# Kernel optimization log

Measured on AMD Instinct MI355X. Metric: run time of the kernel, lower is better.

## Reference

```python
"""Two-layer hybrid decoder trunk (parallel gated mixers + causal ConvFFN).

Inputs:
  x          (BATCH, SEQ, D_MODEL) float32 residual stream
  positions  (BATCH, SEQ) int32 absolute token positions (used by rotary)
  per-layer parameters stacked on a leading DEPTH axis, plus final_norm (D_MODEL,)
Output: (BATCH, SEQ, D_MODEL) float32.

Each layer:
  h = RMSNorm(x); one combined projection h @ w_in whose columns are partitioned into
  NSA (q, three K/V pairs, branch gates), FoX (q, k, v, forget logits), MLA (q latent,
  kv latent, decoupled rotary key) and three per-channel merge-gate slabs.
  Mixers A (NSA), B (FoX), C (MLA) run in parallel, each branch output is projected to
  D_MODEL, merged as sum_i sigmoid(gate_i) * branch_i, then one output projection.
  x += mixer(h); x += ConvFFN(RMSNorm(x)). Final RMSNorm.
"""
import jax, jax.numpy as jnp
from jax import lax
import numpy as np

D_MODEL = 1024
BATCH = 8
SEQ = 4096
DEPTH = 2

HEAD_DIM = 64
ROPE_THETA = 500000.0
PARTIAL_ROT = HEAD_DIM // 4
NORM_EPS = 1e-6
Q_BLOCK = 128

NSA_HEADS = 8
NSA_GROUPS = 2
NSA_REP = NSA_HEADS // NSA_GROUPS
CMP_LEN = 32
CMP_STRIDE = 16
CMP_HID = 4 * HEAD_DIM
SLC_LEN = 64
SLC_TOPK = 16
WIN = 512
NSA_Q_BLOCK = 32

FOX_HEADS = 8

MLA_HEADS = 8
MLA_Q_LORA = 384
MLA_KV_LORA = 256
MLA_NOPE = 64
MLA_ROPE = 32
MLA_V = 64

D_FF = 2816
CONV_W = 3

NSA_W = NSA_HEADS * HEAD_DIM
NSA_KV_W = NSA_GROUPS * HEAD_DIM
FOX_W = FOX_HEADS * HEAD_DIM
MLA_W = MLA_HEADS * MLA_V

IN_SIZES = (
    NSA_W,
    6 * NSA_KV_W,
    3 * NSA_HEADS,
    3 * FOX_W,
    FOX_HEADS,
    MLA_Q_LORA,
    MLA_KV_LORA,
    MLA_ROPE,
    3 * D_MODEL,
)
N_IN = NSA_W + 6 * NSA_KV_W + 3 * NSA_HEADS + 3 * FOX_W + FOX_HEADS + MLA_Q_LORA + MLA_KV_LORA + MLA_ROPE + 3 * D_MODEL


def rms_norm(x, g):
    xf = x.astype(jnp.float32)
    y = xf * lax.rsqrt(jnp.mean(xf * xf, axis=-1, keepdims=True) + NORM_EPS)
    return (y * g.astype(jnp.float32)).astype(x.dtype)


def rotary(x, positions, rot_dim):
    """Rotate-half rotary on the first rot_dim dims of x (B, S, ..., d)."""
    half = rot_dim // 2
    inv_freq = ROPE_THETA ** (-jnp.arange(half, dtype=jnp.float32) / half)
    ang = positions.astype(jnp.float32)[..., None] * inv_freq
    ang = ang.reshape(ang.shape[:2] + (1,) * (x.ndim - 3) + (half,))
    cos, sin = jnp.cos(ang), jnp.sin(ang)
    xr = x[..., :rot_dim].astype(jnp.float32)
    x1, x2 = xr[..., :half], xr[..., half:]
    rot = jnp.concatenate([x1 * cos - x2 * sin, x2 * cos + x1 * sin], axis=-1).astype(x.dtype)
    return jnp.concatenate([rot, x[..., rot_dim:]], axis=-1)


def masked_softmax(s, mask):
    """float32 softmax over the last axis; rows with no visible key give zeros."""
    s = jnp.where(mask, s.astype(jnp.float32), -jnp.inf)
    m = jnp.max(s, axis=-1, keepdims=True)
    m = jnp.where(jnp.isfinite(m), m, 0.0)
    p = jnp.exp(s - m)
    return p / jnp.maximum(jnp.sum(p, axis=-1, keepdims=True), 1e-30)


def causal_attention_blocked(q, k, v, scale, log_decay=None):
    """Dense causal softmax attention swept over 128-query blocks.
    q, k: (B, S, H, dk); v: (B, S, H, dv); log_decay: (B, S, H) cumulative sum of log f
    (FoX bias F_t - F_s), or None."""
    B, S, H, _ = q.shape
    dv = v.shape[-1]
    k_pos = jnp.arange(S)
    F = None if log_decay is None else jnp.transpose(log_decay, (0, 2, 1))

    def block(i):
        t0 = i * Q_BLOCK
        qb = lax.dynamic_slice_in_dim(q, t0, Q_BLOCK, axis=1)
        s = jnp.einsum('bqhd,bshd->bhqs', qb, k).astype(jnp.float32) * scale
        if F is not None:
            fq = lax.dynamic_slice_in_dim(F, t0, Q_BLOCK, axis=2)
            s = s + fq[..., None] - F[:, :, None, :]
        q_pos = t0 + jnp.arange(Q_BLOCK)
        p = masked_softmax(s, k_pos[None, :] <= q_pos[:, None])
        return jnp.einsum('bhqs,bshd->bqhd', p.astype(v.dtype), v)

    out = lax.map(block, jnp.arange(S // Q_BLOCK))
    return jnp.moveaxis(out, 0, 1).reshape(B, S, H, dv)


def nsa_mixer(q, kv, gate_logits, positions, pe_k, w1_k, w2_k, pe_v, w1_v, w2_v):
    """Native sparse attention: compressed + gathered top-k blocks + sliding window."""
    B, S, _ = q.shape
    G, R, Dh = NSA_GROUPS, NSA_REP, HEAD_DIM
    scale = Dh ** -0.5
    q = q.reshape(B, S, G, R, Dh)
    k_cmp, v_cmp, k_slc, v_slc, k_win, v_win = [t.reshape(B, S, G, Dh) for t in jnp.split(kv, 6, axis=-1)]

    n_cmp = (S - CMP_LEN) // CMP_STRIDE + 1
    blk_idx = CMP_STRIDE * np.arange(n_cmp)[:, None] + np.arange(CMP_LEN)[None, :]

    def compress(t, pe, w1, w2):
        blocks = t[:, blk_idx] + pe[:, None, :]
        blocks = jnp.transpose(blocks, (0, 1, 3, 2, 4)).reshape(B, n_cmp, G, CMP_LEN * Dh)
        return jax.nn.gelu(blocks @ w1) @ w2

    kc = compress(k_cmp, pe_k, w1_k, w2_k)
    vc = compress(v_cmp, pe_v, w1_v, w2_v)
    t_np = np.arange(S)
    cmp_end = CMP_STRIDE * np.arange(n_cmp) + CMP_LEN - 1
    s_cmp = jnp.einsum('bsgrd,bngd->bgrsn', q, kc).astype(jnp.float32) * scale
    p_cmp = masked_softmax(s_cmp, cmp_end[None, :] <= t_np[:, None])
    o_cmp = jnp.einsum('bgrsn,bngd->bsgrd', p_cmp.astype(vc.dtype), vc)

    n_slc = S // SLC_LEN
    c0 = CMP_STRIDE * np.arange(n_cmp)[:, None]
    s0 = SLC_LEN * np.arange(n_slc)[None, :]
    overlap = np.clip(np.minimum(c0 + CMP_LEN, s0 + SLC_LEN) - np.maximum(c0, s0), 0, None) / CMP_LEN
    imp = jnp.einsum('bgrsn,nj->bgsj', p_cmp, jnp.asarray(overlap, jnp.float32))
    cur = t_np // SLC_LEN
    j = np.arange(n_slc)
    forced = (j[None, :] == 0) | (j[None, :] == cur[:, None]) | (j[None, :] == cur[:, None] - 1)
    future = j[None, :] > cur[:, None]
    imp = jnp.where(forced, 1e9, jnp.where(future, -1e9, imp))
    n_top = min(SLC_TOPK, n_slc)
    _, sel = lax.top_k(imp, n_top)

    q_r = rotary(q, positions, PARTIAL_ROT)
    k_slc = rotary(k_slc, positions, PARTIAL_ROT)
    k_win = rotary(k_win, positions, PARTIAL_ROT)
    k_slc_b = jnp.transpose(k_slc.reshape(B, n_slc, SLC_LEN, G, Dh), (0, 3, 1, 2, 4))
    v_slc_b = jnp.transpose(v_slc.reshape(B, n_slc, SLC_LEN, G, Dh), (0, 3, 1, 2, 4))
    pad = ((0, 0), (WIN, 0), (0, 0), (0, 0))
    k_win_p = jnp.pad(k_win, pad)
    v_win_p = jnp.pad(v_win, pad)
    b_ix = jnp.arange(B)[:, None, None, None]
    g_ix = jnp.arange(G)[None, :, None, None]
    QB = NSA_Q_BLOCK

    def block(i):
        t0 = i * QB
        qb = lax.dynamic_slice_in_dim(q_r, t0, QB, axis=1)
        tq = t0 + jnp.arange(QB)
        idx = lax.dynamic_slice_in_dim(sel, t0, QB, axis=2)
        kg = k_slc_b[b_ix, g_ix, idx]
        vg = v_slc_b[b_ix, g_ix, idx]
        s = jnp.einsum('bqgrd,bgqnld->bgrqnl', qb, kg).astype(jnp.float32) * scale
        s_pos = idx[..., None] * SLC_LEN + jnp.arange(SLC_LEN)
        m_sel = (s_pos <= tq[None, None, :, None, None]).reshape(B, G, 1, QB, n_top * SLC_LEN)
        p = masked_softmax(s.reshape(B, G, R, QB, n_top * SLC_LEN), m_sel)
        o_s = jnp.einsum('bgrqk,bgqkd->bqgrd', p.astype(vg.dtype), vg.reshape(B, G, QB, n_top * SLC_LEN, Dh))
        kw = lax.dynamic_slice_in_dim(k_win_p, t0, QB + WIN, axis=1)
        vw = lax.dynamic_slice_in_dim(v_win_p, t0, QB + WIN, axis=1)
        s_w = jnp.einsum('bqgrd,bkgd->bgrqk', qb, kw).astype(jnp.float32) * scale
        kpos = t0 - WIN + jnp.arange(QB + WIN)
        diff = tq[:, None] - kpos[None, :]
        m_win = (kpos[None, :] >= 0) & (diff >= 0) & (diff < WIN)
        p_w = masked_softmax(s_w, m_win)
        o_w = jnp.einsum('bgrqk,bkgd->bqgrd', p_w.astype(vw.dtype), vw)
        return o_s, o_w

    o_slc, o_win = lax.map(block, jnp.arange(S // QB))
    o_slc = jnp.moveaxis(o_slc, 0, 1).reshape(B, S, G, R, Dh)
    o_win = jnp.moveaxis(o_win, 0, 1).reshape(B, S, G, R, Dh)
    g = jax.nn.sigmoid(gate_logits.astype(jnp.float32)).astype(q.dtype).reshape(B, S, G, R, 3)
    o = g[..., 0:1] * o_cmp + g[..., 1:2] * o_slc + g[..., 2:3] * o_win
    return o.reshape(B, S, NSA_W)


def fox_mixer(qkv, f_logits, b_forget):
    """Forgetting attention: softmax logits + sum_{s<j<=t} log sigmoid(w_f x_j + b_f)."""
    B, S, _ = qkv.shape
    q, k, v = [t.reshape(B, S, FOX_HEADS, HEAD_DIM) for t in jnp.split(qkv, 3, axis=-1)]
    log_f = jax.nn.log_sigmoid(f_logits.astype(jnp.float32) + b_forget.astype(jnp.float32))
    F = jnp.cumsum(log_f, axis=1)
    o = causal_attention_blocked(q, k, v, HEAD_DIM ** -0.5, F)
    return o.reshape(B, S, FOX_W)


def mla_mixer(c_q, c_kv, k_rope, positions, q_norm, w_uq, kv_norm, w_ukv):
    """Multi-head latent attention with low-rank q / kv latents and decoupled rotary key."""
    B, S, _ = c_q.shape
    H = MLA_HEADS
    q = (rms_norm(c_q, q_norm) @ w_uq).reshape(B, S, H, MLA_NOPE + MLA_ROPE)
    kv = (rms_norm(c_kv, kv_norm) @ w_ukv).reshape(B, S, H, MLA_NOPE + MLA_V)
    q_nope, q_pe = q[..., :MLA_NOPE], rotary(q[..., MLA_NOPE:], positions, MLA_ROPE)
    k_nope, v = kv[..., :MLA_NOPE], kv[..., MLA_NOPE:]
    k_pe = rotary(k_rope, positions, MLA_ROPE)
    qf = jnp.concatenate([q_nope, q_pe], axis=-1)
    kf = jnp.concatenate([k_nope, jnp.broadcast_to(k_pe[:, :, None, :], (B, S, H, MLA_ROPE))], axis=-1)
    o = causal_attention_blocked(qf, kf, v, (MLA_NOPE + MLA_ROPE) ** -0.5)
    return o.reshape(B, S, MLA_W)


def hybrid_mixer(x, positions, norm, w_in, b_forget, pe_k, w1_k, w2_k, pe_v, w1_v, w2_v,
                 q_norm, w_uq, kv_norm, w_ukv, w_br_nsa, w_br_fox, w_br_mla, w_out):
    B, S, D = x.shape
    h = rms_norm(x, norm)
    proj = h @ w_in
    (nsa_q, nsa_kv, nsa_g, fox_qkv, fox_f, mla_cq, mla_ckv, mla_kr, merge_g) = jnp.split(
        proj, np.cumsum(IN_SIZES)[:-1].tolist(), axis=-1)
    o_nsa = nsa_mixer(nsa_q, nsa_kv, nsa_g, positions, pe_k, w1_k, w2_k, pe_v, w1_v, w2_v)
    o_fox = fox_mixer(fox_qkv, fox_f, b_forget)
    o_mla = mla_mixer(mla_cq, mla_ckv, mla_kr, positions, q_norm, w_uq, kv_norm, w_ukv)
    gates = jax.nn.sigmoid(merge_g.astype(jnp.float32)).astype(x.dtype).reshape(B, S, 3, D)
    merged = (gates[:, :, 0] * (o_nsa @ w_br_nsa)
              + gates[:, :, 1] * (o_fox @ w_br_fox)
              + gates[:, :, 2] * (o_mla @ w_br_mla))
    return merged @ w_out


def conv_ffn(x, norm, w_up, conv_w, conv_b, w_down):
    """Gated MLP with a causal depthwise conv (width 3) on the activation path."""
    S = x.shape[1]
    h = rms_norm(x, norm)
    u, v = jnp.split(h @ w_up, 2, axis=-1)
    up = jnp.pad(u, ((0, 0), (CONV_W - 1, 0), (0, 0)))
    uc = sum(conv_w[k] * up[:, k:k + S] for k in range(CONV_W)) + conv_b
    return (jax.nn.silu(uc) * v) @ w_down


def setup_inputs(seed: int = 0) -> dict:
    key = jax.random.key(seed)
    ks = jax.random.split(key, 32)
    f32 = jnp.float32
    L = DEPTH

    def nrm(i, shape, scale):
        return jax.random.normal(ks[i], shape, f32) * scale

    x = nrm(0, (BATCH, SEQ, D_MODEL), 1.0)
    positions = (jax.random.randint(ks[1], (BATCH, 1), 0, 1024, dtype=jnp.int32)
                 + jnp.arange(SEQ, dtype=jnp.int32)[None, :])
    return {
        "x": x,
        "positions": positions,
        "mix_norm": 1.0 + nrm(2, (L, D_MODEL), 0.02),
        "w_in": nrm(3, (L, D_MODEL, N_IN), D_MODEL ** -0.5),
        "b_forget": jax.random.uniform(ks[4], (L, FOX_HEADS), f32, 2.0, 6.0),
        "cmp_pe_k": nrm(5, (L, CMP_LEN, HEAD_DIM), 0.1),
        "cmp_w1_k": nrm(6, (L, CMP_LEN * HEAD_DIM, CMP_HID), (CMP_LEN * HEAD_DIM) ** -0.5),
        "cmp_w2_k": nrm(7, (L, CMP_HID, HEAD_DIM), CMP_HID ** -0.5),
        "cmp_pe_v": nrm(8, (L, CMP_LEN, HEAD_DIM), 0.1),
        "cmp_w1_v": nrm(9, (L, CMP_LEN * HEAD_DIM, CMP_HID), (CMP_LEN * HEAD_DIM) ** -0.5),
        "cmp_w2_v": nrm(10, (L, CMP_HID, HEAD_DIM), CMP_HID ** -0.5),
        "mla_q_norm": 1.0 + nrm(11, (L, MLA_Q_LORA), 0.02),
        "mla_w_uq": nrm(12, (L, MLA_Q_LORA, MLA_HEADS * (MLA_NOPE + MLA_ROPE)), MLA_Q_LORA ** -0.5),
        "mla_kv_norm": 1.0 + nrm(13, (L, MLA_KV_LORA), 0.02),
        "mla_w_ukv": nrm(14, (L, MLA_KV_LORA, MLA_HEADS * (MLA_NOPE + MLA_V)), MLA_KV_LORA ** -0.5),
        "w_br_nsa": nrm(15, (L, NSA_W, D_MODEL), NSA_W ** -0.5),
        "w_br_fox": nrm(16, (L, FOX_W, D_MODEL), FOX_W ** -0.5),
        "w_br_mla": nrm(17, (L, MLA_W, D_MODEL), MLA_W ** -0.5),
        "w_out": nrm(18, (L, D_MODEL, D_MODEL), D_MODEL ** -0.5),
        "ffn_norm": 1.0 + nrm(19, (L, D_MODEL), 0.02),
        "w_up": nrm(20, (L, D_MODEL, 2 * D_FF), D_MODEL ** -0.5),
        "conv_w": nrm(21, (L, CONV_W, D_FF), CONV_W ** -0.5),
        "conv_b": nrm(22, (L, D_FF), 0.02),
        "w_down": nrm(23, (L, D_FF, D_MODEL), D_FF ** -0.5),
        "final_norm": 1.0 + nrm(24, (D_MODEL,), 0.02),
    }


def reference(x, positions, mix_norm, w_in, b_forget, cmp_pe_k, cmp_w1_k, cmp_w2_k,
              cmp_pe_v, cmp_w1_v, cmp_w2_v, mla_q_norm, mla_w_uq, mla_kv_norm, mla_w_ukv,
              w_br_nsa, w_br_fox, w_br_mla, w_out, ffn_norm, w_up, conv_w, conv_b, w_down,
              final_norm):
    h = x
    for l in range(DEPTH):
        h = h + hybrid_mixer(h, positions, mix_norm[l], w_in[l], b_forget[l],
                             cmp_pe_k[l], cmp_w1_k[l], cmp_w2_k[l],
                             cmp_pe_v[l], cmp_w1_v[l], cmp_w2_v[l],
                             mla_q_norm[l], mla_w_uq[l], mla_kv_norm[l], mla_w_ukv[l],
                             w_br_nsa[l], w_br_fox[l], w_br_mla[l], w_out[l])
        h = h + conv_ffn(h, ffn_norm[l], w_up[l], conv_w[l], conv_b[l], w_down[l])
    return rms_norm(h, final_norm)
```

## Files before the change

kernel.hip:

```cpp
#include <hip/hip_runtime.h>
#include <hip/hip_cooperative_groups.h>
#include <stdint.h>
#include <stdio.h>
#include <type_traits>
namespace cg = cooperative_groups;

#ifndef ONE_LAUNCH
#define ONE_LAUNCH 1
#endif

#define DI __device__ __forceinline__
typedef unsigned short bf16_t;
typedef short bf16x8 __attribute__((ext_vector_type(8)));
typedef float f32x4 __attribute__((ext_vector_type(4)));
typedef float f32x16 __attribute__((ext_vector_type(16)));
typedef float f32x2 __attribute__((ext_vector_type(2)));
typedef __bf16 bfx2 __attribute__((ext_vector_type(2)));
typedef unsigned u32x4 __attribute__((ext_vector_type(4)));
typedef unsigned u32x2 __attribute__((ext_vector_type(2)));
typedef unsigned long long u64;

constexpr int T_ = 32768, S_ = 4096, NB_ = 8, D_ = 1024, DFF_ = 2816, NIN_ = 6592;
constexpr float EPS_ = 1e-6f;
constexpr float LOG2E_ = 1.4426950408889634f;
constexpr float QS64_ = 0.125f * LOG2E_;
constexpr float QS96_ = 0.10206207261596577f * LOG2E_;

constexpr size_t W_IN = 0;
constexpr size_t W_G = W_IN + (size_t)3584 * 1024;
constexpr size_t W_1K = W_G + (size_t)3072 * 1024;
constexpr size_t W_1V = W_1K + (size_t)256 * 2048;
constexpr size_t W_2K = W_1V + (size_t)256 * 2048;
constexpr size_t W_2V = W_2K + (size_t)64 * 256;
constexpr size_t W_UQ = W_2V + (size_t)64 * 256;
constexpr size_t W_UKV = W_UQ + (size_t)768 * 384;
constexpr size_t W_BN = W_UKV + (size_t)1024 * 256;
constexpr size_t W_BF = W_BN + (size_t)1024 * 512;
constexpr size_t W_BM = W_BF + (size_t)1024 * 512;
constexpr size_t W_OUT = W_BM + (size_t)1024 * 512;
constexpr size_t W_UP = W_OUT + (size_t)1024 * 1024;
constexpr size_t W_DN = W_UP + (size_t)5632 * 1024;
constexpr size_t W_LAYER = W_DN + (size_t)1024 * 2816;

constexpr size_t al256(size_t x) { return (x + 255) & ~(size_t)255; }
constexpr size_t O_BAR = 0;
constexpr size_t O_W = 16384;
constexpr size_t O_BIAS1 = al256(O_W + 2 * W_LAYER * 2);
constexpr size_t O_ROPE8 = al256(O_BIAS1 + 2 * 2 * 256 * 4);
constexpr size_t O_ROPE16 = al256(O_ROPE8 + (size_t)T_ * 16 * 4);
constexpr size_t O_XG = al256(O_ROPE16 + (size_t)T_ * 32 * 4);
constexpr size_t O_SSQ = al256(O_XG + (size_t)T_ * 1024 * 2);
constexpr size_t O_CSSQ = al256(O_SSQ + (size_t)T_ * 16 * 4);
constexpr size_t O_NSAQ = al256(O_CSSQ + (size_t)T_ * 16 * 4);
constexpr size_t O_KVCMP = O_NSAQ + (size_t)T_ * 512 * 2;
constexpr size_t O_KSLC = O_KVCMP + (size_t)T_ * 256 * 2;
constexpr size_t O_KWIN = O_KSLC + (size_t)T_ * 128 * 2;
constexpr size_t O_MERGED = O_NSAQ;
constexpr size_t O_VSLCT = O_KWIN + (size_t)T_ * 128 * 2;
constexpr size_t O_VWINT = O_VSLCT + (size_t)T_ * 128 * 2;
constexpr size_t O_FOXQ = O_VWINT + (size_t)T_ * 128 * 2;
constexpr size_t O_FOXK = O_FOXQ + (size_t)T_ * 512 * 2;
constexpr size_t O_FOXVT = O_FOXK + (size_t)T_ * 512 * 2;
constexpr size_t O_MLAQ = O_FOXVT + (size_t)T_ * 512 * 2;
constexpr size_t O_MLAKN = O_MLAQ + (size_t)T_ * 768 * 2;
constexpr size_t O_ACT = O_FOXQ;
constexpr size_t O_MLAVT = O_MLAKN + (size_t)T_ * 512 * 2;
constexpr size_t O_MLAKPE = O_MLAVT + (size_t)T_ * 512 * 2;
constexpr size_t O_ONSA = O_MLAKPE + (size_t)T_ * 32 * 2;
constexpr size_t O_CQ = O_ONSA;
constexpr size_t O_CKV = O_CQ + (size_t)T_ * 384 * 2;
constexpr size_t O_CEND = O_CKV + (size_t)T_ * 256 * 2;
constexpr size_t O_GATES = al256(O_CEND > O_ONSA + (size_t)T_ * 512 * 2 ? O_CEND : O_ONSA + (size_t)T_ * 512 * 2);
constexpr size_t O_LOGF = al256(O_GATES + (size_t)T_ * 24 * 4);
constexpr size_t O_F2 = al256(O_LOGF + (size_t)T_ * 8 * 4);
constexpr size_t O_KCP = al256(O_F2 + (size_t)T_ * 8 * 4);
constexpr size_t O_SEL = al256(O_KCP + (size_t)2 * 2 * 4096 * 64 * 4);
constexpr size_t O_END = al256(O_SEL + (size_t)NB_ * 2 * S_ * 8);

struct Params {
  const float* x; const int* pos; const float* mix_norm; const float* w_in; const float* b_forget;
  const float* pe_k; const float* w1_k; const float* w2_k; const float* pe_v; const float* w1_v; const float* w2_v;
  const float* q_norm; const float* w_uq; const float* kv_norm; const float* w_ukv;
  const float* wbr_nsa; const float* wbr_fox; const float* wbr_mla; const float* w_out;
  const float* ffn_norm; const float* w_up; const float* conv_w; const float* conv_b; const float* w_down; const float* final_norm;
  float* out; unsigned char* ws;
};

constexpr int SMEM_BYTES = 73728;

DI int TIDX() { int t = (int)threadIdx.x; asm volatile("" : "+v"(t)); return t; }
DI unsigned pk2(float lo, float hi) { f32x2 v = {lo, hi}; return __builtin_bit_cast(unsigned, __builtin_convertvector(v, bfx2)); }
DI bf16_t f2bf(float x) { return (bf16_t)(pk2(x, 0.f) & 0xffffu); }
DI float bf2f(bf16_t h) { return __uint_as_float(((unsigned)h) << 16); }
DI float sigmoidf_(float x) { return 1.f / (1.f + __expf(-x)); }
DI float gelu_tanh(float x) { const float u = 0.7978845608028654f * (x + 0.044715f * x * x * x); return x / (1.f + __expf(-2.f * u)); }
DI float ex2(float x) { return __builtin_amdgcn_exp2f(x); }
DI f32x16 mfma32(bf16x8 a, bf16x8 b, f32x16 c) { return __builtin_amdgcn_mfma_f32_32x32x16_bf16(a, b, c, 0, 0, 0); }
DI f32x4 mfma16(bf16x8 a, bf16x8 b, f32x4 c) { return __builtin_amdgcn_mfma_f32_16x16x32_bf16(a, b, c, 0, 0, 0); }
DI float rstd_from16(const float* p, float inv_n) {
  const f32x4 a = *(const f32x4*)p, b = *(const f32x4*)(p + 4), c = *(const f32x4*)(p + 8), d = *(const f32x4*)(p + 12);
  const float s = ((a[0] + a[1]) + (a[2] + a[3])) + ((b[0] + b[1]) + (b[2] + b[3])) + ((c[0] + c[1]) + (c[2] + c[3])) + ((d[0] + d[1]) + (d[2] + d[3]));
  return rsqrtf(s * inv_n + EPS_);
}

constexpr int LDT = 72;
template <int NJ> struct GemmLds { static constexpr int BN = 32 * NJ; static constexpr int A_ELEMS = 128 * LDT, B_ELEMS = BN * LDT, STAGE = A_ELEMS + B_ELEMS; };

template <int NJ, bool SWAP, class AP, class BP>
DI void gemm_main(f32x4 (&acc)[4][NJ], const AP& ap, int a_kstep, const BP& bp, int b_kstep, int nk, bf16_t* smem) {
  typedef GemmLds<NJ> L;
  constexpr int CB = L::BN / 32;
  const int tid = TIDX(), lane = tid & 63, wid = tid >> 6, wm = wid >> 1, wn = wid & 1, l15 = lane & 15, quad = lane >> 4;
  unsigned pa[4], pb[CB]; bool oka[4];
#pragma unroll
  for (int i = 0; i < 4; ++i) { const int c = tid + 256 * i; pa[i] = ap(c >> 3) + (c & 7) * 8; oka[i] = ap.ok(c >> 3); }
#pragma unroll
  for (int i = 0; i < CB; ++i) { const int c = tid + 256 * i; pb[i] = bp(c >> 3) + (c & 7) * 8; }
  u32x4 ra[2][4], rb[2][CB];
  auto gload = [&](int kt, auto setc) {
    constexpr int st = decltype(setc)::value;
    const bf16_t* ab = ap.base + (size_t)kt * a_kstep; const bf16_t* bb = bp.base + (size_t)kt * b_kstep;
#pragma unroll
    for (int i = 0; i < 4; ++i) ra[st][i] = *(const u32x4*)(ab + pa[i]);
#pragma unroll
    for (int i = 0; i < CB; ++i) rb[st][i] = *(const u32x4*)(bb + pb[i]);
  };
  auto sstore = [&](int buf, auto setc) {
    constexpr int st = decltype(setc)::value;
    bf16_t* As = smem + buf * L::STAGE; bf16_t* Bs = As + L::A_ELEMS;
#pragma unroll
    for (int i = 0; i < 4; ++i) { const int c = tid + 256 * i; *(u32x4*)(As + (c >> 3) * LDT + (c & 7) * 8) = oka[i] ? ra[st][i] : (u32x4){0u, 0u, 0u, 0u}; }
#pragma unroll
    for (int i = 0; i < CB; ++i) { const int c = tid + 256 * i; *(u32x4*)(Bs + (c >> 3) * LDT + (c & 7) * 8) = rb[st][i]; }
  };
  auto compute = [&](int buf) {
    const bf16_t* As = smem + buf * L::STAGE + (wm * 64 + l15) * LDT + quad * 8;
    const bf16_t* Bs = smem + buf * L::STAGE + L::A_ELEMS + (wn * 16 * NJ + l15) * LDT + quad * 8;
#pragma unroll
    for (int ks = 0; ks < 2; ++ks) {
      bf16x8 a[4];
#pragma unroll
      for (int i = 0; i < 4; ++i) a[i] = *(const bf16x8*)(As + i * 16 * LDT + ks * 32);
#pragma unroll
      for (int j = 0; j < NJ; ++j) {
        const bf16x8 b = *(const bf16x8*)(Bs + j * 16 * LDT + ks * 32);
#pragma unroll
        for (int i = 0; i < 4; ++i) acc[i][j] = SWAP ? mfma16(b, a[i], acc[i][j]) : mfma16(a[i], b, acc[i][j]);
      }
    }
  };
  typedef std::integral_constant<int, 0> S0; typedef std::integral_constant<int, 1> S1;
  gload(0, S0{}); gload(1, S1{});
  sstore(0, S0{}); __syncthreads();
  for (int kt = 0; kt < nk; kt += 2) {
    if (kt + 2 < nk) gload(kt + 2, S0{});
    __builtin_amdgcn_sched_barrier(0);
    compute(0);
    sstore(1, S1{});
    __syncthreads();
    if (kt + 3 < nk) gload(kt + 3, S1{});
    __builtin_amdgcn_sched_barrier(0);
    compute(1);
    if (kt + 2 < nk) sstore(0, S0{});
    __syncthreads();
  }
}
template <int NJ> DI void zero_acc(f32x4 (&acc)[4][NJ]) {
#pragma unroll
  for (int i = 0; i < 4; ++i)
#pragma unroll
    for (int j = 0; j < NJ; ++j) acc[i][j] = (f32x4){0.f, 0.f, 0.f, 0.f};
}
struct RowPtr { const bf16_t* base; size_t ld; DI unsigned operator()(int r) const { return (unsigned)r * (unsigned)ld; } DI bool ok(int) const { return true; } };


template <class F> DI void xcd_tiles(int MPX, int NT, F&& body) {
  const int xcd = blockIdx.x & 7, slot = blockIdx.x >> 3, nslots = gridDim.x >> 3, total = MPX * NT;
  for (int li = slot; li < total; li += nslots) {
    const int mg = li / (8 * NT), rem = li - mg * 8 * NT;
    const int gsz = (MPX - mg * 8) < 8 ? (MPX - mg * 8) : 8;
    const int tn = rem / gsz, mi = rem - tn * gsz;
    body(xcd * MPX + mg * 8 + mi, tn);
  }
}
DI int map_col(int map, int n) {
  if (map == 0) return n;
  if (map == 1) {
    if (n < 1280) return n;
    if (n < 2816) return 1304 + (n - 1280);
    if (n < 3200) return 2848 + (n - 2816);
    if (n < 3456) return 3232 + (n - 3200);
    const int c = n - 3456;
    if (c < 24) return 1280 + c;
    if (c < 32) return 2840 + (c - 24);
    if (c < 64) return 3488 + (c - 32);
    return -1;
  }
  if (map == 2) { const int j = n >> 7, c = n & 127; return c < 64 ? j * 64 + c : DFF_ + j * 64 + (c - 64); }
  if (map == 3) { return n < 512 ? (n >> 6) * 128 + (n & 63) : ((n - 512) >> 6) * 128 + 64 + ((n - 512) & 63); }
  return n;
}
struct WJob { const float* src; const float* scale; bf16_t* dst; int K, N, ld, map, off; };
DI void prep_weight_tile(const WJob& j, int tile, float* lds) {
  const int ntn = j.N >> 6, tk = tile / ntn, tn = tile % ntn, tid = TIDX();
  const int n = tn * 64 + (tid & 63); const int sc = map_col(j.map, n);
#pragma unroll 4
  for (int i = 0; i < 16; ++i) {
    const int kk = (tid >> 6) + 4 * i, k = tk * 64 + kk;
    float v = sc >= 0 ? j.src[(size_t)k * j.ld + j.off + sc] : 0.f;
    if (j.scale) v *= j.scale[k];
    lds[kk * 65 + (tid & 63)] = v;
  }
  __syncthreads();
  const int nn = tid >> 2, k0 = (tid & 3) * 16;
  unsigned w[8];
#pragma unroll
  for (int e = 0; e < 8; ++e) w[e] = pk2(lds[(k0 + 2 * e) * 65 + nn], lds[(k0 + 2 * e + 1) * 65 + nn]);
  bf16_t* d = j.dst + (size_t)(tn * 64 + nn) * j.K + tk * 64 + k0;
  *(u32x4*)d = (u32x4){w[0], w[1], w[2], w[3]}; *(u32x4*)(d + 8) = (u32x4){w[4], w[5], w[6], w[7]};
  __syncthreads();
}
DI WJob get_wjob(const Params& p, int layer, int id) {
  bf16_t* wl = (bf16_t*)(p.ws + O_W) + (size_t)layer * W_LAYER; WJob j; j.scale = nullptr; j.map = 0; j.off = 0;
  switch (id) {
    case 0: j.src = p.w_in + (size_t)layer * 1024 * NIN_; j.dst = wl + W_IN; j.K = 1024; j.N = 3584; j.ld = NIN_; j.map = 1; break;
    case 1: j.src = p.w_in + (size_t)layer * 1024 * NIN_; j.dst = wl + W_G; j.K = 1024; j.N = 3072; j.ld = NIN_; j.off = 3520; break;
    case 2: j.src = p.w1_k + (size_t)layer * 2048 * 256; j.dst = wl + W_1K; j.K = 2048; j.N = 256; j.ld = 256; break;
    case 3: j.src = p.w1_v + (size_t)layer * 2048 * 256; j.dst = wl + W_1V; j.K = 2048; j.N = 256; j.ld = 256; break;
    case 4: j.src = p.w2_k + (size_t)layer * 256 * 64; j.dst = wl + W_2K; j.K = 256; j.N = 64; j.ld = 64; break;
    case 5: j.src = p.w2_v + (size_t)layer * 256 * 64; j.dst = wl + W_2V; j.K = 256; j.N = 64; j.ld = 64; break;
    case 6: j.src = p.w_uq + (size_t)layer * 384 * 768; j.dst = wl + W_UQ; j.K = 384; j.N = 768; j.ld = 768; j.scale = p.q_norm + layer * 384; break;
    case 7: j.src = p.w_ukv + (size_t)layer * 256 * 1024; j.dst = wl + W_UKV; j.K = 256; j.N = 1024; j.ld = 1024; j.scale = p.kv_norm + layer * 256; j.map = 3; break;
    case 8: j.src = p.wbr_nsa + (size_t)layer * 512 * 1024; j.dst = wl + W_BN; j.K = 512; j.N = 1024; j.ld = 1024; break;
    case 9: j.src = p.wbr_fox + (size_t)layer * 512 * 1024; j.dst = wl + W_BF; j.K = 512; j.N = 1024; j.ld = 1024; break;
    case 10: j.src = p.wbr_mla + (size_t)layer * 512 * 1024; j.dst = wl + W_BM; j.K = 512; j.N = 1024; j.ld = 1024; break;
    case 11: j.src = p.w_out + (size_t)layer * 1024 * 1024; j.dst = wl + W_OUT; j.K = 1024; j.N = 1024; j.ld = 1024; break;
    case 12: j.src = p.w_up + (size_t)layer * 1024 * 5632; j.dst = wl + W_UP; j.K = 1024; j.N = 5632; j.ld = 5632; j.map = 2; break;
    default: j.src = p.w_down + (size_t)layer * 2816 * 1024; j.dst = wl + W_DN; j.K = 2816; j.N = 1024; j.ld = 1024; break;
  }
  return j;
}
constexpr int WTILES_LAYER = (int)(W_LAYER / 4096);
constexpr int P0_XITEMS = T_ / 32;
constexpr int P0_ROPE_ITEMS = T_ / 256;
constexpr int P0_ITEMS = 2 * WTILES_LAYER + 4 + P0_ROPE_ITEMS + P0_XITEMS;

DI void xg_rows(const float* x, const float* g, bf16_t* xg, float* ssq, int row0) {
  const int lane = TIDX() & 63, wid = TIDX() >> 6;
  for (int rr = 0; rr < 8; ++rr) {
    const int t = row0 + wid * 8 + rr; const float* xr = x + (size_t)t * D_; float s = 0.f;
#pragma unroll
    for (int c = 0; c < 4; ++c) {
      const int k = c * 256 + lane * 4; const f32x4 v = *(const f32x4*)(xr + k), gv = *(const f32x4*)(g + k);
      s += v[0] * v[0] + v[1] * v[1] + v[2] * v[2] + v[3] * v[3];
      *(u32x2*)(xg + (size_t)t * D_ + k) = (u32x2){pk2(v[0] * gv[0], v[1] * gv[1]), pk2(v[2] * gv[2], v[3] * gv[3])};
    }
#pragma unroll
    for (int o = 32; o >= 1; o >>= 1) s += __shfl_xor(s, o);
    if (lane < 16) ssq[(size_t)t * 16 + lane] = lane == 0 ? s : 0.f;
  }
}
DI void phase_prep(const Params& p, unsigned char* smem) {
  for (int it = blockIdx.x; it < P0_ITEMS; it += gridDim.x) {
    int i = it;
    if (i < 2 * WTILES_LAYER) {
      const int layer = i / WTILES_LAYER; int t = i % WTILES_LAYER; int id = 0;
      for (;; ++id) { const WJob j = get_wjob(p, layer, id); const int nt = (j.K >> 6) * (j.N >> 6); if (t < nt) { prep_weight_tile(j, t, (float*)smem); break; } t -= nt; }
      continue;
    }
    i -= 2 * WTILES_LAYER;
    if (i < 4) {
      const int layer = i >> 1, kv = i & 1, c = TIDX();
      const float* pe = (kv ? p.pe_v : p.pe_k) + (size_t)layer * 2048; const float* w1 = (kv ? p.w1_v : p.w1_k) + (size_t)layer * 2048 * 256;
      float s = 0.f;
      for (int kk = 0; kk < 2048; ++kk) s += pe[kk] * w1[(size_t)kk * 256 + c];
      ((float*)(p.ws + O_BIAS1))[(layer * 2 + kv) * 256 + c] = s;
      continue;
    }
    i -= 4;
    if (i < P0_ROPE_ITEMS) {
      const int t = i * 256 + TIDX(); const float fp = (float)p.pos[t];
      float* r8 = (float*)(p.ws + O_ROPE8) + (size_t)t * 16; float* r16 = (float*)(p.ws + O_ROPE16) + (size_t)t * 32;
      for (int f = 0; f < 24; ++f) {
        const int half = f < 8 ? 8 : 16, idx = f < 8 ? f : f - 8;
        const float inv = exp2f(-(float)idx / (float)half * 18.931568569324174f);
        const float ang = fp * inv;
        const double rev = (double)ang * 0.15915494309189535; const float fr = (float)(rev - floor(rev));
        const float sn = __builtin_amdgcn_sinf(fr), cs = __builtin_amdgcn_cosf(fr);
        if (f < 8) { r8[2 * idx] = cs; r8[2 * idx + 1] = sn; } else { r16[2 * idx] = cs; r16[2 * idx + 1] = sn; }
      }
      continue;
    }
    i -= P0_ROPE_ITEMS;
    xg_rows(p.x, p.mix_norm, (bf16_t*)(p.ws + O_XG), (float*)(p.ws + O_SSQ), i * 32);
  }
}

template <bool SWAP> DI void inproj_tile(const Params& p, int layer, int tm, int tn, bf16_t* smem) {
  const bf16_t* wl = (const bf16_t*)(p.ws + O_W) + (size_t)layer * W_LAYER;
  f32x4 acc[4][4]; zero_acc<4>(acc);
  RowPtr ap{(const bf16_t*)(p.ws + O_XG) + (size_t)tm * 128 * D_, (size_t)D_}, bp{wl + W_IN + (size_t)tn * 128 * D_, (size_t)D_};
  gemm_main<4, SWAP>(acc, ap, 64, bp, 64, 16, smem);
  const int lane = TIDX() & 63, wid = TIDX() >> 6, wm = wid >> 1, wn = wid & 1, l15 = lane & 15, quad = lane >> 4;
  const float* ssq = (const float*)(p.ws + O_SSQ);
  if constexpr (!SWAP) {
    bf16_t* dst; int hh;
    if (tn == 7) { dst = (bf16_t*)(p.ws + O_VSLCT); hh = 2; } else if (tn == 9) { dst = (bf16_t*)(p.ws + O_VWINT); hh = 2; } else { dst = (bf16_t*)(p.ws + O_FOXVT); hh = 8; }
    const int hbase = (tn >= 18 ? (tn - 18) * 2 : 0) + wn;
#pragma unroll
    for (int i = 0; i < 4; ++i) {
      const int t0 = tm * 128 + wm * 64 + i * 16 + quad * 4; const int b = t0 >> 12, s = t0 & 4095;
      float rs[4];
#pragma unroll
      for (int r = 0; r < 4; ++r) rs[r] = rstd_from16(ssq + (size_t)(t0 + r) * 16, 1.f / 1024.f);
#pragma unroll
      for (int j = 0; j < 4; ++j) {
        const int d = j * 16 + l15;
        *(u32x2*)(dst + ((size_t)(b * hh + hbase) * 64 + d) * S_ + s) = (u32x2){pk2(acc[i][j][0] * rs[0], acc[i][j][1] * rs[1]), pk2(acc[i][j][2] * rs[2], acc[i][j][3] * rs[3])};
      }
    }
    return;
  } else {
#pragma unroll
    for (int i = 0; i < 4; ++i) {
      const int t = tm * 128 + wm * 64 + i * 16 + l15; const float rs = rstd_from16(ssq + (size_t)t * 16, 1.f / 1024.f);
      const int cw = wn * 64 + quad * 4;
      if (tn < 4 || (tn >= 10 && tn < 14)) {
        bf16_t* dst = (bf16_t*)(p.ws + (tn < 4 ? O_NSAQ : O_FOXQ)) + (size_t)t * 512 + (tn < 4 ? tn : tn - 10) * 128 + cw; const float sc = rs * QS64_;
#pragma unroll
        for (int j = 0; j < 4; ++j) *(u32x2*)(dst + j * 16) = (u32x2){pk2(acc[i][j][0] * sc, acc[i][j][1] * sc), pk2(acc[i][j][2] * sc, acc[i][j][3] * sc)};
      } else if (tn == 4 || tn == 5) {
        bf16_t* dst = (bf16_t*)(p.ws + O_KVCMP) + (size_t)t * 256 + (tn - 4) * 128 + cw;
#pragma unroll
        for (int j = 0; j < 4; ++j) *(u32x2*)(dst + j * 16) = (u32x2){pk2(acc[i][j][0] * rs, acc[i][j][1] * rs), pk2(acc[i][j][2] * rs, acc[i][j][3] * rs)};
      } else if (tn == 6 || tn == 8) {
        bf16_t* dst = (bf16_t*)(p.ws + (tn == 6 ? O_KSLC : O_KWIN)) + (size_t)t * 128 + cw;
        const float* rp = (const float*)(p.ws + O_ROPE8) + (size_t)t * 16 + (quad & 1) * 8;
        float v[4], o[4];
#pragma unroll
        for (int r = 0; r < 4; ++r) { v[r] = acc[i][0][r] * rs; o[r] = __shfl_xor(v[r], 32); }
#pragma unroll
        for (int r = 0; r < 4; ++r) { const float cs = rp[2 * r], sn = rp[2 * r + 1]; v[r] = quad < 2 ? v[r] * cs - o[r] * sn : v[r] * cs + o[r] * sn; }
        *(u32x2*)(dst) = (u32x2){pk2(v[0], v[1]), pk2(v[2], v[3])};
#pragma unroll
        for (int j = 1; j < 4; ++j) *(u32x2*)(dst + j * 16) = (u32x2){pk2(acc[i][j][0] * rs, acc[i][j][1] * rs), pk2(acc[i][j][2] * rs, acc[i][j][3] * rs)};
      } else if (tn >= 14 && tn < 18) {
        bf16_t* dst = (bf16_t*)(p.ws + O_FOXK) + (size_t)t * 512 + (tn - 14) * 128 + cw;
#pragma unroll
        for (int j = 0; j < 4; ++j) *(u32x2*)(dst + j * 16) = (u32x2){pk2(acc[i][j][0] * rs, acc[i][j][1] * rs), pk2(acc[i][j][2] * rs, acc[i][j][3] * rs)};
      } else if (tn >= 22 && tn < 27) {
        const bool isq = tn < 25; const int ct = isq ? tn - 22 : tn - 25;
        bf16_t* dst = isq ? (bf16_t*)(p.ws + O_CQ) + (size_t)t * 384 + ct * 128 + cw : (bf16_t*)(p.ws + O_CKV) + (size_t)t * 256 + ct * 128 + cw;
        float s = 0.f;
#pragma unroll
        for (int j = 0; j < 4; ++j) {
          const float a0 = acc[i][j][0] * rs, a1 = acc[i][j][1] * rs, a2 = acc[i][j][2] * rs, a3 = acc[i][j][3] * rs;
          s += a0 * a0 + a1 * a1 + a2 * a2 + a3 * a3;
          *(u32x2*)(dst + j * 16) = (u32x2){pk2(a0, a1), pk2(a2, a3)};
        }
        s += __shfl_xor(s, 16); s += __shfl_xor(s, 32);
        if (quad == 0) ((float*)(p.ws + O_CSSQ))[(size_t)t * 16 + (isq ? 0 : 8) + ct * 2 + wn] = s;
      } else if (tn == 27) {
        if (wn == 0) {
          float* gt = (float*)(p.ws + O_GATES) + (size_t)t * 24; float* lf = (float*)(p.ws + O_LOGF) + (size_t)t * 8;
#pragma unroll
          for (int r = 0; r < 4; ++r) gt[quad * 4 + r] = sigmoidf_(acc[i][0][r] * rs);
          if (quad < 2) {
#pragma unroll
            for (int r = 0; r < 4; ++r) gt[16 + quad * 4 + r] = sigmoidf_(acc[i][1][r] * rs);
          } else {
#pragma unroll
            for (int r = 0; r < 4; ++r) { const int h = (quad - 2) * 4 + r; const float xx = acc[i][1][r] * rs + p.b_forget[layer * 8 + h]; lf[h] = fminf(xx, 0.f) - log1pf(__expf(-fabsf(xx))); }
          }
          const float* rp = (const float*)(p.ws + O_ROPE16) + (size_t)t * 32 + quad * 8; float o1[4], o2[4];
#pragma unroll
          for (int r = 0; r < 4; ++r) { const float cs = rp[2 * r], sn = rp[2 * r + 1], x1 = acc[i][2][r] * rs, x2 = acc[i][3][r] * rs; o1[r] = x1 * cs - x2 * sn; o2[r] = x2 * cs + x1 * sn; }
          bf16_t* kp = (bf16_t*)(p.ws + O_MLAKPE) + (size_t)t * 32 + quad * 4;
          *(u32x2*)kp = (u32x2){pk2(o1[0], o1[1]), pk2(o1[2], o1[3])}; *(u32x2*)(kp + 16) = (u32x2){pk2(o2[0], o2[1]), pk2(o2[2], o2[3])};
        }
      }
    }
  }
}
constexpr int PA_ITEMS = 256 * 28;
DI void phase_inproj(const Params& p, int layer, unsigned char* smem) {
  xcd_tiles(32, 28, [&](int tm, int tn) {
    const bool vt = (tn == 7 || tn == 9 || (tn >= 18 && tn < 22));
    if (vt) inproj_tile<false>(p, layer, tm, tn, (bf16_t*)smem); else inproj_tile<true>(p, layer, tm, tn, (bf16_t*)smem);
  });
}

template <bool SWAP> DI void mlaup_tile(const Params& p, int layer, int tm, int tn, bf16_t* smem) {
  const bf16_t* wl = (const bf16_t*)(p.ws + O_W) + (size_t)layer * W_LAYER;
  f32x4 acc[4][4]; zero_acc<4>(acc);
  const bool isq = tn < 6; const int K = isq ? 384 : 256;
  RowPtr ap{isq ? (const bf16_t*)(p.ws + O_CQ) + (size_t)tm * 128 * 384 : (const bf16_t*)(p.ws + O_CKV) + (size_t)tm * 128 * 256, (size_t)K};
  RowPtr bp{isq ? wl + W_UQ + (size_t)tn * 128 * 384 : wl + W_UKV + (size_t)(tn - 6) * 128 * 256, (size_t)K};
  gemm_main<4, SWAP>(acc, ap, 64, bp, 64, K / 64, smem);
  const int lane = TIDX() & 63, wid = TIDX() >> 6, wm = wid >> 1, wn = wid & 1, l15 = lane & 15, quad = lane >> 4;
  const float* cssq = (const float*)(p.ws + O_CSSQ);
  if constexpr (!SWAP) {
    bf16_t* dst = (bf16_t*)(p.ws + O_MLAVT); const int h = (tn - 10) * 2 + wn;
#pragma unroll
    for (int i = 0; i < 4; ++i) {
      const int t0 = tm * 128 + wm * 64 + i * 16 + quad * 4; const int b = t0 >> 12, s = t0 & 4095; float rs[4];
#pragma unroll
      for (int r = 0; r < 4; ++r) { const float* c = cssq + (size_t)(t0 + r) * 16 + 8; rs[r] = rsqrtf((c[0] + c[1] + c[2] + c[3]) * (1.f / 256.f) + EPS_); }
#pragma unroll
      for (int j = 0; j < 4; ++j) {
        const int d = j * 16 + l15;
        *(u32x2*)(dst + ((size_t)(b * 8 + h) * 64 + d) * S_ + s) = (u32x2){pk2(acc[i][j][0] * rs[0], acc[i][j][1] * rs[1]), pk2(acc[i][j][2] * rs[2], acc[i][j][3] * rs[3])};
      }
    }
  } else {
#pragma unroll
    for (int i = 0; i < 4; ++i) {
      const int t = tm * 128 + wm * 64 + i * 16 + l15; const float* c = cssq + (size_t)t * 16;
      if (isq) {
        const float rs = rsqrtf((c[0] + c[1] + c[2] + c[3] + c[4] + c[5]) * (1.f / 384.f) + EPS_) * QS96_;
        const int n0 = tn * 128 + wn * 64; bf16_t* dst = (bf16_t*)(p.ws + O_MLAQ) + (size_t)t * 768 + n0 + quad * 4;
        const float* rp = (const float*)(p.ws + O_ROPE16) + (size_t)t * 32 + quad * 8;
#pragma unroll
        for (int j = 0; j < 4; ++j) {
          const int c0 = (n0 + j * 16) % 96;
          if (c0 < 64) { *(u32x2*)(dst + j * 16) = (u32x2){pk2(acc[i][j][0] * rs, acc[i][j][1] * rs), pk2(acc[i][j][2] * rs, acc[i][j][3] * rs)}; }
          else if (c0 == 64 && j < 3) {
            float o1[4], o2[4];
#pragma unroll
            for (int r = 0; r < 4; ++r) { const float cs = rp[2 * r], sn = rp[2 * r + 1], x1 = acc[i][j][r] * rs, x2 = acc[i][j < 3 ? j + 1 : j][r] * rs; o1[r] = x1 * cs - x2 * sn; o2[r] = x2 * cs + x1 * sn; }
            *(u32x2*)(dst + j * 16) = (u32x2){pk2(o1[0], o1[1]), pk2(o1[2], o1[3])}; *(u32x2*)(dst + j * 16 + 16) = (u32x2){pk2(o2[0], o2[1]), pk2(o2[2], o2[3])};
          }
        }
      } else {
        const float rs = rsqrtf((c[8] + c[9] + c[10] + c[11]) * (1.f / 256.f) + EPS_);
        bf16_t* dst = (bf16_t*)(p.ws + O_MLAKN) + (size_t)t * 512 + (tn - 6) * 128 + wn * 64 + quad * 4;
#pragma unroll
        for (int j = 0; j < 4; ++j) *(u32x2*)(dst + j * 16) = (u32x2){pk2(acc[i][j][0] * rs, acc[i][j][1] * rs), pk2(acc[i][j][2] * rs, acc[i][j][3] * rs)};
      }
    }
  }
}
struct CmpRowPtr { const bf16_t* base; int r0;
  DI unsigned operator()(int r) const { int R = r0 + r; if (R >= 4080) R = 0; const int b = R / 510, rem = R - b * 510, n = rem >> 1, g = rem & 1; return (unsigned)(b * S_ + 16 * n) * 256u + g * 64; }
  DI bool ok(int r) const { return r0 + r < 4080; } };
DI void compress_item(const Params& p, int layer, int item, bf16_t* smem) {
  const int kv = item >> 6, nh = (item >> 5) & 1, tm = item & 31;
  const bf16_t* wl = (const bf16_t*)(p.ws + O_W) + (size_t)layer * W_LAYER;
  f32x4 acc[4][4]; zero_acc<4>(acc);
  CmpRowPtr ap{(const bf16_t*)(p.ws + O_KVCMP) + kv * 128, tm * 128};
  RowPtr bp{wl + (kv ? W_1V : W_1K) + (size_t)nh * 128 * 2048, (size_t)2048};
  gemm_main<4, true>(acc, ap, 256, bp, 64, 32, smem);
  const int lane = TIDX() & 63, wid = TIDX() >> 6, wm = wid >> 1, wn = wid & 1, l15 = lane & 15, quad = lane >> 4;
  constexpr int LDH = 136; bf16_t* H = smem;
  const float* b1 = (const float*)(p.ws + O_BIAS1) + (layer * 2 + kv) * 256 + nh * 128;
#pragma unroll
  for (int i = 0; i < 4; ++i)
#pragma unroll
    for (int j = 0; j < 4; ++j) {
      const int row = wm * 64 + i * 16 + l15, col = wn * 64 + j * 16 + quad * 4; const f32x4 bv = *(const f32x4*)(b1 + col);
      *(u32x2*)(H + row * LDH + col) = (u32x2){pk2(gelu_tanh(acc[i][j][0] + bv[0]), gelu_tanh(acc[i][j][1] + bv[1])), pk2(gelu_tanh(acc[i][j][2] + bv[2]), gelu_tanh(acc[i][j][3] + bv[3]))};
    }
  __syncthreads();
  f32x4 a2[2][4];
#pragma unroll
  for (int i = 0; i < 2; ++i)
#pragma unroll
    for (int j = 0; j < 4; ++j) a2[i][j] = (f32x4){0.f, 0.f, 0.f, 0.f};
  const bf16_t* w2 = wl + (kv ? W_2V : W_2K) + nh * 128;
#pragma unroll
  for (int ks = 0; ks < 4; ++ks) {
    bf16x8 a[2], b[4];
#pragma unroll
    for (int i = 0; i < 2; ++i) a[i] = *(const bf16x8*)(H + (wid * 32 + i * 16 + l15) * LDH + ks * 32 + quad * 8);
#pragma unroll
    for (int j = 0; j < 4; ++j) b[j] = *(const bf16x8*)(w2 + (size_t)(j * 16 + l15) * 256 + ks * 32 + quad * 8);
#pragma unroll
    for (int i = 0; i < 2; ++i)
#pragma unroll
      for (int j = 0; j < 4; ++j) a2[i][j] = mfma16(a[i], b[j], a2[i][j]);
  }
  float* kcp = (float*)(p.ws + O_KCP) + (size_t)(kv * 2 + nh) * 4096 * 64;
#pragma unroll
  for (int i = 0; i < 2; ++i)
#pragma unroll
    for (int j = 0; j < 4; ++j)
#pragma unroll
      for (int r = 0; r < 4; ++r) { const int R = tm * 128 + wid * 32 + i * 16 + quad * 4 + r; kcp[(size_t)R * 64 + j * 16 + l15] = a2[i][j][r]; }
  __syncthreads();
}
DI void foxscan_item(const Params& p, int item, float* lds) {
  const int b = item >> 3, h = item & 7, tid = TIDX();
  const float* lf = (const float*)(p.ws + O_LOGF) + (size_t)b * S_ * 8 + h; float v[16]; float s = 0.f;
#pragma unroll
  for (int i = 0; i < 16; ++i) { s += lf[(size_t)(tid * 16 + i) * 8]; v[i] = s; }
  lds[tid] = s; __syncthreads();
  float off = 0.f;
  for (int i = 0; i < tid; ++i) off += lds[i];
  float* F2 = (float*)(p.ws + O_F2) + (size_t)(b * 8 + h) * S_ + tid * 16;
#pragma unroll
  for (int i = 0; i < 16; ++i) F2[i] = -(off + v[i]) * LOG2E_;
  __syncthreads();
}
constexpr int PB_ITEMS = 128 + 64 + 256 * 14;
DI void phase_b(const Params& p, int layer, unsigned char* smem) {
  for (int it = blockIdx.x; it < 192; it += gridDim.x) {
    if (it < 128) compress_item(p, layer, it, (bf16_t*)smem);
    else foxscan_item(p, it - 128, (float*)smem);
  }
  xcd_tiles(32, 14, [&](int tm, int tn) { if (tn >= 10) mlaup_tile<false>(p, layer, tm, tn, (bf16_t*)smem); else mlaup_tile<true>(p, layer, tm, tn, (bf16_t*)smem); });
}

constexpr int KC_LD = 72, VC_LD = 264;
DI void cmp_item(const Params& p, int item, unsigned char* smem_) {
  const int b = item >> 7, g = (item >> 6) & 1, tt = item & 63, t0 = tt * 64;
  const int tid = TIDX(), lane = tid & 63, wid = tid >> 6, l15 = lane & 15, quad = lane >> 4;
  bf16_t* kcs = (bf16_t*)smem_;
  bf16_t* vcs = kcs + 256 * KC_LD;
  float* imps = (float*)smem_;
  const int nmax = (t0 + 32) >> 4;
  const int nsub = t0 == 0 && false ? 0 : ((nmax >> 4) + 1);
  {
    const float* k0 = (const float*)(p.ws + O_KCP), *k1 = k0 + (size_t)4096 * 64, *v0 = k0 + (size_t)2 * 4096 * 64, *v1 = k0 + (size_t)3 * 4096 * 64;
    const int nrows = ((nsub + 1) & ~1) * 16;
    for (int e = tid; e < nrows * 16; e += 256) {
      const int n = e >> 4, d4 = (e & 15) * 4;
      f32x4 kk = {0.f, 0.f, 0.f, 0.f}, vv = {0.f, 0.f, 0.f, 0.f};
      if (n < 255) { const size_t R = (size_t)(b * 510 + n * 2 + g) * 64 + d4; kk = *(const f32x4*)(k0 + R) + *(const f32x4*)(k1 + R); vv = *(const f32x4*)(v0 + R) + *(const f32x4*)(v1 + R); }
      *(u32x2*)(kcs + n * KC_LD + d4) = (u32x2){pk2(kk[0], kk[1]), pk2(kk[2], kk[3])};
#pragma unroll
      for (int r = 0; r < 4; ++r) vcs[(d4 + r) * VC_LD + n] = f2bf(vv[r]);
    }
  }
  __syncthreads();
  const int tq = t0 + wid * 16 + l15;
  const size_t trow = (size_t)b * S_ + tq;
  float impa[16], p3a[16];
#pragma unroll
  for (int s = 0; s < 16; ++s) { impa[s] = 0.f; p3a[s] = 0.f; }
  const float* gts = (const float*)(p.ws + O_GATES) + trow * 24;
#pragma unroll 1
  for (int r4 = 0; r4 < 4; ++r4) {
    const int head = g * 4 + r4;
    const bf16_t* qp = (const bf16_t*)(p.ws + O_NSAQ) + trow * 512 + head * 64 + quad * 8;
    const bf16x8 q0 = *(const bf16x8*)qp, q1 = *(const bf16x8*)(qp + 32);
    auto score = [&](int s) -> f32x4 {
      const bf16_t* kr = kcs + (s * 16 + l15) * KC_LD + quad * 8;
      f32x4 a = {0.f, 0.f, 0.f, 0.f};
      a = mfma16(*(const bf16x8*)kr, q0, a); a = mfma16(*(const bf16x8*)(kr + 32), q1, a);
#pragma unroll
      for (int r = 0; r < 4; ++r) { const int n = s * 16 + quad * 4 + r; a[r] = (16 * n + 31 <= tq) ? a[r] : -INFINITY; }
      return a;
    };
    float mx = -INFINITY;
#pragma unroll 1
    for (int s = 0; s < nsub; ++s) { const f32x4 a = score(s); mx = fmaxf(mx, fmaxf(fmaxf(a[0], a[1]), fmaxf(a[2], a[3]))); }
    mx = fmaxf(mx, __shfl_xor(mx, 16)); mx = fmaxf(mx, __shfl_xor(mx, 32));
    if (mx == -INFINITY) mx = 0.f;
    float sum = 0.f;
#pragma unroll 1
    for (int s = 0; s < nsub; ++s) { const f32x4 a = score(s); sum += (ex2(a[0] - mx) + ex2(a[1] - mx)) + (ex2(a[2] - mx) + ex2(a[3] - mx)); }
    sum += __shfl_xor(sum, 16); sum += __shfl_xor(sum, 32);
    const float inv = 1.f / fmaxf(sum, 1e-30f);
    f32x4 oacc[4];
#pragma unroll
    for (int j = 0; j < 4; ++j) oacc[j] = (f32x4){0.f, 0.f, 0.f, 0.f};
#pragma unroll
    for (int c = 0; c < 8; ++c) {
      asm volatile("" ::: "memory");
      if (2 * c < nsub) {
        f32x4 pa = score(2 * c), pb = {-INFINITY, -INFINITY, -INFINITY, -INFINITY};
        if (2 * c + 1 < nsub) pb = score(2 * c + 1);
#pragma unroll
        for (int r = 0; r < 4; ++r) { pa[r] = ex2(pa[r] - mx) * inv; pb[r] = ex2(pb[r] - mx) * inv; }
        impa[2 * c] += pa[0] + pa[1] + pa[2] + 0.5f * pa[3]; p3a[2 * c] += pa[3];
        impa[2 * c + 1] += pb[0] + pb[1] + pb[2] + 0.5f * pb[3]; p3a[2 * c + 1] += pb[3];
        const u32x4 pw = {pk2(pa[0], pa[1]), pk2(pa[2], pa[3]), pk2(pb[0], pb[1]), pk2(pb[2], pb[3])};
        const bf16x8 pf = __builtin_bit_cast(bf16x8, pw);
#pragma unroll
        for (int j = 0; j < 4; ++j) {
          const bf16_t* vr = vcs + (j * 16 + l15) * VC_LD + c * 32 + quad * 4;
          const u32x2 lo = *(const u32x2*)vr, hi = *(const u32x2*)(vr + 16);
          const u32x4 vw = {lo[0], lo[1], hi[0], hi[1]};
          oacc[j] = mfma16(__builtin_bit_cast(bf16x8, vw), pf, oacc[j]);
        }
      }
    }
    const float g0 = gts[head * 3 + 0];
    bf16_t* op = (bf16_t*)(p.ws + O_ONSA) + trow * 512 + head * 64 + quad * 4;
#pragma unroll
    for (int j = 0; j < 4; ++j) *(u32x2*)(op + j * 16) = (u32x2){pk2(oacc[j][0] * g0, oacc[j][1] * g0), pk2(oacc[j][2] * g0, oacc[j][3] * g0)};
  }
  __syncthreads();
  float* myimp = imps + wid * 1024 + l15 * 64;
  const int cur = tq >> 6;
#pragma unroll
  for (int s = 0; s < 16; ++s) {
    const float up = __shfl(p3a[s], (lane + 48) & 63);
    const float up0 = s ? __shfl(p3a[s ? s - 1 : 0], (lane + 48) & 63) : 0.f;
    const float prev = quad ? up : up0;
    float v = impa[s] + 0.5f * prev;
    const int j = 4 * s + quad;
    if (j == 0 || j == cur || j == cur - 1) v = 1e9f; else if (j > cur) v = -1e9f;
    myimp[j] = v;
  }
  __syncthreads();
  u64* sel = (u64*)(p.ws + O_SEL) + (size_t)(b * 2 + g) * S_ + t0 + wid * 16;
#pragma unroll 1
  for (int q = 0; q < 16; ++q) {
    const float mine = imps[wid * 1024 + q * 64 + lane]; int rank = 0;
#pragma unroll
    for (int i = 0; i < 64; ++i) { const float v = __uint_as_float(__builtin_amdgcn_readlane(__float_as_uint(mine), i)); rank += (v > mine || (v == mine && i < lane)) ? 1 : 0; }
    const u64 m = __ballot(rank < 16);
    if (lane == 0) sel[q] = m;
  }
  __syncthreads();
}
constexpr int PC_ITEMS = NB_ * 2 * 64;
DI void phase_c(const Params& p, unsigned char* smem) { for (int it = blockIdx.x; it < PC_ITEMS; it += gridDim.x) cmp_item(p, it, smem); }

enum { M_FOX = 0, M_MLA = 1, M_WIN = 2, M_SLC = 3 };
template <int MODE> struct ACfg { static constexpr int DQK = MODE == M_MLA ? 96 : 64, KLD = DQK + 8, KCH = DQK / 8 * 64 / 256, K_ELEMS = 64 * KLD, V_ELEMS = 64 * 72, STAGE = K_ELEMS + V_ELEMS + 128; };
struct AState { f32x16 o[2]; float m, l; };

template <int MODE>
DI void flash_pass(AState& st, const bf16x8* qf, u64 tmask, u64 wmask,
                   const bf16_t* kbase, size_t kld, const bf16_t* kpe, const bf16_t* vtbase, const float* fbias,
                   int tq, u64 mysel, bf16_t* smem) {
  typedef ACfg<MODE> C;
  const int tid = TIDX(), lane = tid & 63, l31 = lane & 31, half = lane >> 5;
  u32x4 rk[C::KCH], rv[2]; float rf = 0.f;
  auto gload = [&](int j) {
    const int k0 = j * 64;
#pragma unroll
    for (int i = 0; i < C::KCH; ++i) {
      const int c = tid + 256 * i;
      if constexpr (MODE == M_MLA) { const int key = c / 12, dc = c % 12; rk[i] = dc < 8 ? *(const u32x4*)(kbase + (size_t)(k0 + key) * kld + dc * 8) : *(const u32x4*)(kpe + (size_t)(k0 + key) * 32 + (dc - 8) * 8); }
      else { const int key = c >> 3, dc = c & 7; rk[i] = *(const u32x4*)(kbase + (size_t)(k0 + key) * kld + dc * 8); }
    }
#pragma unroll
    for (int i = 0; i < 2; ++i) { const int c = tid + 256 * i, d = c >> 3, kc = c & 7; rv[i] = *(const u32x4*)(vtbase + (size_t)d * S_ + k0 + kc * 8); }
    if constexpr (MODE == M_FOX) { if (tid < 64) rf = fbias[k0 + tid]; }
  };
  auto sstore = [&](int buf) {
    bf16_t* Ks = smem + buf * C::STAGE; bf16_t* Vs = Ks + C::K_ELEMS;
#pragma unroll
    for (int i = 0; i < C::KCH; ++i) {
      const int c = tid + 256 * i;
      if constexpr (MODE == M_MLA) { const int key = c / 12, dc = c % 12; *(u32x4*)(Ks + key * C::KLD + dc * 8) = rk[i]; }
      else { const int key = c >> 3, dc = c & 7; *(u32x4*)(Ks + key * C::KLD + dc * 8) = rk[i]; }
    }
#pragma unroll
    for (int i = 0; i < 2; ++i) {
      const int c = tid + 256 * i, d = c >> 3, kc = c & 7, cgp = kc >> 1, a = kc & 1;
      bf16_t* dst = Vs + d * 72 + cgp * 16 + 4 * a;
      *(u32x2*)dst = (u32x2){rv[i][0], rv[i][1]}; *(u32x2*)(dst + 8) = (u32x2){rv[i][2], rv[i][3]};
    }
    if constexpr (MODE == M_FOX) { if (tid < 64) ((float*)(Vs + C::V_ELEMS))[tid] = rf; }
  };
  u64 tm = tmask;
  if (tm == 0) return;
  int j = __builtin_ctzll(tm); tm &= tm - 1;
  gload(j); sstore(0); __syncthreads();
  int buf = 0;
  const int tmin = __builtin_amdgcn_readfirstlane(tq - l31), tmax = tmin + 31;
  while (true) {
    const int jn = tm ? __builtin_ctzll(tm) : -1; if (tm) tm &= tm - 1;
    if (jn >= 0) gload(jn);
    if ((wmask >> j) & 1) {
      const bf16_t* Ks = smem + buf * C::STAGE; const bf16_t* Vs = Ks + C::K_ELEMS;
      f32x16 s0, s1;
#pragma unroll
      for (int r = 0; r < 16; ++r) { s0[r] = 0.f; s1[r] = 0.f; }
      const bf16_t* kr = Ks + l31 * C::KLD + half * 8;
#pragma unroll
      for (int ks = 0; ks < C::DQK / 16; ++ks) {
        s0 = mfma32(*(const bf16x8*)(kr + ks * 16), qf[ks], s0);
        s1 = mfma32(*(const bf16x8*)(kr + 32 * C::KLD + ks * 16), qf[ks], s1);
      }
      const int k0 = j * 64;
      if constexpr (MODE == M_FOX) {
        const float* fb = (const float*)(Vs + C::V_ELEMS) + 4 * half;
#pragma unroll
        for (int g4 = 0; g4 < 4; ++g4) {
          const f32x4 b0 = *(const f32x4*)(fb + 8 * g4), b1 = *(const f32x4*)(fb + 32 + 8 * g4);
#pragma unroll
          for (int r = 0; r < 4; ++r) { s0[4 * g4 + r] += b0[r]; s1[4 * g4 + r] += b1[r]; }
        }
      }
      bool need = k0 + 63 > tmin;
      if constexpr (MODE == M_WIN) need = need || (k0 <= tmax - 512);
      if constexpr (MODE == M_SLC) need = true;
      if (need) {
        const bool rowok = MODE == M_SLC ? ((mysel >> j) & 1) != 0 : true;
#pragma unroll
        for (int r = 0; r < 16; ++r) {
          const int key = k0 + (r & 3) + 8 * (r >> 2) + 4 * half;
          bool ok0 = rowok && key <= tq, ok1 = rowok && key + 32 <= tq;
          if constexpr (MODE == M_WIN) { ok0 = ok0 && (tq - key < 512); ok1 = ok1 && (tq - key - 32 < 512); }
          s0[r] = ok0 ? s0[r] : -INFINITY; s1[r] = ok1 ? s1[r] : -INFINITY;
        }
      }
      float mx = -INFINITY;
#pragma unroll
      for (int r = 0; r < 16; ++r) mx = fmaxf(mx, fmaxf(s0[r], s1[r]));
      mx = fmaxf(mx, __shfl_xor(mx, 32));
      const float mn = fmaxf(st.m, mx), alpha = ex2(st.m - mn);
      st.m = mn;
      float sum = 0.f;
#pragma unroll
      for (int r = 0; r < 16; ++r) { s0[r] = ex2(s0[r] - mn); s1[r] = ex2(s1[r] - mn); sum += s0[r] + s1[r]; }
      st.l = st.l * alpha + sum;
#pragma unroll
      for (int r = 0; r < 16; ++r) { st.o[0][r] *= alpha; st.o[1][r] *= alpha; }
      const bf16_t* vr = Vs + l31 * 72 + half * 8;
#pragma unroll
      for (int c = 0; c < 4; ++c) {
        u32x4 pw;
        if (c < 2) pw = (u32x4){pk2(s0[8 * c + 0], s0[8 * c + 1]), pk2(s0[8 * c + 2], s0[8 * c + 3]), pk2(s0[8 * c + 4], s0[8 * c + 5]), pk2(s0[8 * c + 6], s0[8 * c + 7])};
        else pw = (u32x4){pk2(s1[8 * (c - 2) + 0], s1[8 * (c - 2) + 1]), pk2(s1[8 * (c - 2) + 2], s1[8 * (c - 2) + 3]), pk2(s1[8 * (c - 2) + 4], s1[8 * (c - 2) + 5]), pk2(s1[8 * (c - 2) + 6], s1[8 * (c - 2) + 7])};
        const bf16x8 pf = __builtin_bit_cast(bf16x8, pw);
        st.o[0] = mfma32(*(const bf16x8*)(vr + c * 16), pf, st.o[0]);
        st.o[1] = mfma32(*(const bf16x8*)(vr + 32 * 72 + c * 16), pf, st.o[1]);
      }
    }
    if (jn >= 0) sstore(buf ^ 1);
    __syncthreads();
    if (jn < 0) break;
    j = jn; buf ^= 1;
  }
}
DI void astate_init(AState& s) {
#pragma unroll
  for (int r = 0; r < 16; ++r) { s.o[0][r] = 0.f; s.o[1][r] = 0.f; }
  s.m = -1e30f; s.l = 0.f;
}
DI u64 lowbits(int n) { return n >= 64 ? ~0ull : ((1ull << n) - 1ull); }

template <int MODE> DI void dense_attn_item(const Params& p, int b, int h, int qt, bf16_t* smem) {
  const int lane = TIDX() & 63, wid = TIDX() >> 6, l31 = lane & 31, half = lane >> 5;
  const int t0 = qt * 128, tq = t0 + wid * 32 + l31; const size_t trow = (size_t)b * S_ + tq;
  constexpr int NQ = ACfg<MODE>::DQK / 16;
  bf16x8 qf[NQ];
  const bf16_t* qp = MODE == M_FOX ? (const bf16_t*)(p.ws + O_FOXQ) + trow * 512 + h * 64 : (const bf16_t*)(p.ws + O_MLAQ) + trow * 768 + h * 96;
#pragma unroll
  for (int ks = 0; ks < NQ; ++ks) qf[ks] = *(const bf16x8*)(qp + ks * 16 + half * 8);
  AState st; astate_init(st);
  const u64 tmask = lowbits(2 * qt + 2), wmask = lowbits(((t0 + wid * 32 + 31) >> 6) + 1);
  if constexpr (MODE == M_FOX)
    flash_pass<M_FOX>(st, qf, tmask, wmask, (const bf16_t*)(p.ws + O_FOXK) + (size_t)b * S_ * 512 + h * 64, 512, nullptr,
                      (const bf16_t*)(p.ws + O_FOXVT) + (size_t)(b * 8 + h) * 64 * S_, (const float*)(p.ws + O_F2) + (size_t)(b * 8 + h) * S_, tq, 0ull, smem);
  else
    flash_pass<M_MLA>(st, qf, tmask, wmask, (const bf16_t*)(p.ws + O_MLAKN) + (size_t)b * S_ * 512 + h * 64, 512, (const bf16_t*)(p.ws + O_MLAKPE) + (size_t)b * S_ * 32,
                      (const bf16_t*)(p.ws + O_MLAVT) + (size_t)(b * 8 + h) * 64 * S_, nullptr, tq, 0ull, smem);
  const float l = st.l + __shfl_xor(st.l, 32), inv = 1.f / fmaxf(l, 1e-30f);
  bf16_t* op = (bf16_t*)qp;
#pragma unroll
  for (int dt = 0; dt < 2; ++dt)
#pragma unroll
    for (int g4 = 0; g4 < 4; ++g4) {
      const int d = dt * 32 + g4 * 8 + half * 4;
      *(u32x2*)(op + d) = (u32x2){pk2(st.o[dt][4 * g4] * inv, st.o[dt][4 * g4 + 1] * inv), pk2(st.o[dt][4 * g4 + 2] * inv, st.o[dt][4 * g4 + 3] * inv)};
    }
}
DI void nsa_attn_item(const Params& p, int b, int g, int qt, bf16_t* smem) {
  const int lane = TIDX() & 63, wid = TIDX() >> 6, l31 = lane & 31, half = lane >> 5;
  const int t0 = qt * 32, tq = t0 + l31, head = g * 4 + wid; const size_t trow = (size_t)b * S_ + tq;
  bf16x8 qf[4];
  const bf16_t* qp = (const bf16_t*)(p.ws + O_NSAQ) + trow * 512 + head * 64;
#pragma unroll
  for (int ks = 0; ks < 4; ++ks) qf[ks] = *(const bf16x8*)(qp + ks * 16 + half * 8);
  {
    const float* rp = (const float*)(p.ws + O_ROPE8) + trow * 16;
    u32x4 me = __builtin_bit_cast(u32x4, qf[0]), ot;
#pragma unroll
    for (int e = 0; e < 4; ++e) ot[e] = __shfl_xor(me[e], 32);
    unsigned res[4];
#pragma unroll
    for (int e = 0; e < 4; ++e) {
      float o2[2];
#pragma unroll
      for (int u = 0; u < 2; ++u) {
        const int f = 2 * e + u; const float cs = rp[2 * f], sn = rp[2 * f + 1];
        const float a = bf2f((bf16_t)(u ? me[e] >> 16 : me[e] & 0xffffu)), o = bf2f((bf16_t)(u ? ot[e] >> 16 : ot[e] & 0xffffu));
        o2[u] = half == 0 ? a * cs - o * sn : a * cs + o * sn;
      }
      res[e] = pk2(o2[0], o2[1]);
    }
    qf[0] = __builtin_bit_cast(bf16x8, (u32x4){res[0], res[1], res[2], res[3]});
  }
  const float* gts = (const float*)(p.ws + O_GATES) + trow * 24 + head * 3;
  const int cur = t0 >> 6;
  f32x16 res[2];
  {
    AState st; astate_init(st);
    const int first = t0 >= 511 ? (t0 - 511) >> 6 : 0;
    const u64 tmask = lowbits(cur + 1) & ~lowbits(first);
    flash_pass<M_WIN>(st, qf, tmask, tmask, (const bf16_t*)(p.ws + O_KWIN) + (size_t)b * S_ * 128 + g * 64, 128, nullptr,
                      (const bf16_t*)(p.ws + O_VWINT) + (size_t)(b * 2 + g) * 64 * S_, nullptr, tq, 0ull, smem);
    const float l = st.l + __shfl_xor(st.l, 32), sc = gts[2] / fmaxf(l, 1e-30f);
#pragma unroll
    for (int r = 0; r < 16; ++r) { res[0][r] = st.o[0][r] * sc; res[1][r] = st.o[1][r] * sc; }
  }
  {
    AState st; astate_init(st);
    const u64 mysel = ((const u64*)(p.ws + O_SEL))[(size_t)(b * 2 + g) * S_ + tq];
    unsigned lo = (unsigned)mysel, hi = (unsigned)(mysel >> 32);
#pragma unroll
    for (int o = 16; o >= 1; o >>= 1) { lo |= __shfl_xor(lo, o); hi |= __shfl_xor(hi, o); }
    const u64 um = (((u64)(unsigned)__builtin_amdgcn_readfirstlane(hi) << 32) | (u64)(unsigned)__builtin_amdgcn_readfirstlane(lo)) & lowbits(cur + 1);
    flash_pass<M_SLC>(st, qf, um, um, (const bf16_t*)(p.ws + O_KSLC) + (size_t)b * S_ * 128 + g * 64, 128, nullptr,
                      (const bf16_t*)(p.ws + O_VSLCT) + (size_t)(b * 2 + g) * 64 * S_, nullptr, tq, mysel, smem);
    const float l = st.l + __shfl_xor(st.l, 32), sc = gts[1] / fmaxf(l, 1e-30f);
#pragma unroll
    for (int r = 0; r < 16; ++r) { res[0][r] += st.o[0][r] * sc; res[1][r] += st.o[1][r] * sc; }
  }
  bf16_t* op = (bf16_t*)(p.ws + O_ONSA) + trow * 512 + head * 64;
#pragma unroll
  for (int dt = 0; dt < 2; ++dt)
#pragma unroll
    for (int g4 = 0; g4 < 4; ++g4) {
      const int d = dt * 32 + g4 * 8 + half * 4;
      const u32x2 oc = *(const u32x2*)(op + d);
      const float c0 = bf2f((bf16_t)(oc[0] & 0xffffu)), c1 = bf2f((bf16_t)(oc[0] >> 16)), c2 = bf2f((bf16_t)(oc[1] & 0xffffu)), c3 = bf2f((bf16_t)(oc[1] >> 16));
      *(u32x2*)(op + d) = (u32x2){pk2(res[dt][4 * g4] + c0, res[dt][4 * g4 + 1] + c1), pk2(res[dt][4 * g4 + 2] + c2, res[dt][4 * g4 + 3] + c3)};
    }
}
constexpr int PD_ITEMS = 32 * 192;
DI void phase_d(const Params& p, unsigned char* smem) {
  for (int it = blockIdx.x; it < PD_ITEMS; it += gridDim.x) {
    const int r = it / 192, w = it % 192, qt = 31 - r;
    if (w < 64) dense_attn_item<M_MLA>(p, w >> 3, w & 7, qt, (bf16_t*)smem);
    else if (w < 128) dense_attn_item<M_FOX>(p, (w - 64) >> 3, (w - 64) & 7, qt, (bf16_t*)smem);
    else { const int i = w - 128, bg = i & 15, q4 = i >> 4; nsa_attn_item(p, bg >> 1, bg & 1, qt * 4 + q4, (bf16_t*)smem); }
  }
}

constexpr int PE_ITEMS = 256 * 16;
DI void merge_tile(const Params& p, int layer, int tm, int tn, bf16_t* smem) {
  const bf16_t* wl = (const bf16_t*)(p.ws + O_W) + (size_t)layer * W_LAYER;
  const int lane = TIDX() & 63, wid = TIDX() >> 6, wm = wid >> 1, wn = wid & 1, l15 = lane & 15, quad = lane >> 4;
  f32x4 mg[4][2]; zero_acc<2>(mg);
  unsigned* gsp = (unsigned*)((unsigned char*)smem + 2 * GemmLds<2>::STAGE * 2) + TIDX();
#pragma unroll 1
  for (int br = 0; br < 3; ++br) {
    {
      f32x4 ga[4][2]; zero_acc<2>(ga);
      RowPtr ap{(const bf16_t*)(p.ws + O_XG) + (size_t)tm * 128 * D_, (size_t)D_}, bp{wl + W_G + ((size_t)br * 1024 + tn * 64) * D_, (size_t)D_};
      gemm_main<2, true>(ga, ap, 64, bp, 64, 16, smem);
#pragma unroll
      for (int i = 0; i < 4; ++i) {
        const float rs = rstd_from16((const float*)(p.ws + O_SSQ) + (size_t)(tm * 128 + wm * 64 + i * 16 + l15) * 16, 1.f / 1024.f);
#pragma unroll
        for (int j = 0; j < 2; ++j) {
          gsp[((i * 2 + j) * 2 + 0) * 256] = pk2(sigmoidf_(ga[i][j][0] * rs), sigmoidf_(ga[i][j][1] * rs));
          gsp[((i * 2 + j) * 2 + 1) * 256] = pk2(sigmoidf_(ga[i][j][2] * rs), sigmoidf_(ga[i][j][3] * rs));
        }
      }
    }
    f32x4 ba[4][2]; zero_acc<2>(ba);
    RowPtr bp2{wl + (br == 0 ? W_BN : br == 1 ? W_BF : W_BM) + (size_t)tn * 64 * 512, (size_t)512};
    const bf16_t* abase = (const bf16_t*)(p.ws + (br == 0 ? O_ONSA : br == 1 ? O_FOXQ : O_MLAQ));
    const int ald = br == 2 ? 768 : 512;
    RowPtr ap2{abase + (size_t)tm * 128 * ald, (size_t)ald};
    gemm_main<2, true>(ba, ap2, br == 2 ? 96 : 64, bp2, 64, 8, smem);
#pragma unroll
    for (int i = 0; i < 4; ++i)
#pragma unroll
      for (int j = 0; j < 2; ++j) {
        const unsigned w0 = gsp[((i * 2 + j) * 2 + 0) * 256], w1 = gsp[((i * 2 + j) * 2 + 1) * 256];
        mg[i][j][0] += bf2f((bf16_t)(w0 & 0xffffu)) * ba[i][j][0];
        mg[i][j][1] += bf2f((bf16_t)(w0 >> 16)) * ba[i][j][1];
        mg[i][j][2] += bf2f((bf16_t)(w1 & 0xffffu)) * ba[i][j][2];
        mg[i][j][3] += bf2f((bf16_t)(w1 >> 16)) * ba[i][j][3];
      }
  }
#pragma unroll
  for (int i = 0; i < 4; ++i) {
    bf16_t* dst = (bf16_t*)(p.ws + O_MERGED) + (size_t)(tm * 128 + wm * 64 + i * 16 + l15) * D_ + tn * 64 + wn * 32 + quad * 4;
#pragma unroll
    for (int j = 0; j < 2; ++j) *(u32x2*)(dst + j * 16) = (u32x2){pk2(mg[i][j][0], mg[i][j][1]), pk2(mg[i][j][2], mg[i][j][3])};
  }
}
DI void phase_e(const Params& p, int layer, unsigned char* smem) {
  xcd_tiles(32, 16, [&](int tm, int tn) { merge_tile(p, layer, tm, tn, (bf16_t*)smem); });
}

DI void resid_tile(const Params& p, const bf16_t* A, int K, const bf16_t* W, const float* xold, const float* gnext, int tm, int tn, bf16_t* smem) {
  f32x4 acc[4][4]; zero_acc<4>(acc);
  RowPtr ap{A + (size_t)tm * 128 * K, (size_t)K}, bp{W + (size_t)tn * 128 * K, (size_t)K};
  gemm_main<4, true>(acc, ap, 64, bp, 64, K / 64, smem);
  const int lane = TIDX() & 63, wid = TIDX() >> 6, wm = wid >> 1, wn = wid & 1, l15 = lane & 15, quad = lane >> 4;
#pragma unroll
  for (int i = 0; i < 4; ++i) {
    const int t = tm * 128 + wm * 64 + i * 16 + l15, c0 = tn * 128 + wn * 64 + quad * 4; float s = 0.f;
#pragma unroll
    for (int j = 0; j < 4; ++j) {
      const size_t off = (size_t)t * D_ + c0 + j * 16;
      const f32x4 xn = *(const f32x4*)(xold + off) + acc[i][j];
      *(f32x4*)(p.out + off) = xn;
      s += xn[0] * xn[0] + xn[1] * xn[1] + xn[2] * xn[2] + xn[3] * xn[3];
      if (gnext) { const f32x4 gv = *(const f32x4*)(gnext + c0 + j * 16); *(u32x2*)((bf16_t*)(p.ws + O_XG) + off) = (u32x2){pk2(xn[0] * gv[0], xn[1] * gv[1]), pk2(xn[2] * gv[2], xn[3] * gv[3])}; }
    }
    s += __shfl_xor(s, 16); s += __shfl_xor(s, 32);
    if (quad == 0) ((float*)(p.ws + O_SSQ))[(size_t)t * 16 + tn * 2 + wn] = s;
  }
}
constexpr int PF_ITEMS = 256 * 8;
DI void phase_f(const Params& p, int layer, unsigned char* smem) {
  const bf16_t* wl = (const bf16_t*)(p.ws + O_W) + (size_t)layer * W_LAYER;
  xcd_tiles(32, 8, [&](int tm, int tn) { resid_tile(p, (const bf16_t*)(p.ws + O_MERGED), 1024, wl + W_OUT, layer == 0 ? p.x : p.out, p.ffn_norm + layer * D_, tm, tn, (bf16_t*)smem); });
}
DI void phase_h(const Params& p, int layer, unsigned char* smem) {
  const bf16_t* wl = (const bf16_t*)(p.ws + O_W) + (size_t)layer * W_LAYER;
  xcd_tiles(32, 8, [&](int tm, int tn) { resid_tile(p, (const bf16_t*)(p.ws + O_ACT), DFF_, wl + W_DN, p.out, layer == 0 ? p.mix_norm + D_ : nullptr, tm, tn, (bf16_t*)smem); });
}

struct UpRowPtr { const bf16_t* base; int s0;
  DI unsigned operator()(int r) const { const int s = s0 + r; return (unsigned)((s < 0 || s >= S_) ? 0 : s) * (unsigned)D_; }
  DI bool ok(int r) const { const int s = s0 + r; return s >= 0 && s < S_; } };
constexpr int PG_MT = 33, PG_ITEMS = NB_ * PG_MT * 44;
DI void ffnup_tile(const Params& p, int layer, int b, int mt, int tn, bf16_t* smem) {
  const bf16_t* wl = (const bf16_t*)(p.ws + O_W) + (size_t)layer * W_LAYER;
  f32x4 acc[4][4]; zero_acc<4>(acc);
  const int s0 = 126 * mt - 2;
  UpRowPtr ap{(const bf16_t*)(p.ws + O_XG) + (size_t)b * S_ * D_, s0}; RowPtr bp{wl + W_UP + (size_t)tn * 128 * D_, (size_t)D_};
  gemm_main<4, true>(acc, ap, 64, bp, 64, 16, smem);
  const int tid = TIDX(), lane = tid & 63, wid = tid >> 6, wm = wid >> 1, wn = wid & 1, l15 = lane & 15, quad = lane >> 4;
  constexpr int LDU = 68; float* U = (float*)smem; float* V = U + 128 * LDU;
#pragma unroll
  for (int i = 0; i < 4; ++i) {
    const int row = wm * 64 + i * 16 + l15, s = s0 + row;
    const float rs = (s >= 0 && s < S_) ? rstd_from16((const float*)(p.ws + O_SSQ) + ((size_t)b * S_ + s) * 16, 1.f / 1024.f) : 0.f;
    float* dst = (wn ? V : U) + row * LDU + quad * 4;
#pragma unroll
    for (int j = 0; j < 4; ++j) *(f32x4*)(dst + j * 16) = acc[i][j] * rs;
  }
  __syncthreads();
  const int c4 = (tid & 15) * 4, cg0 = tn * 64 + c4;
  const float* cw = p.conv_w + (size_t)layer * 3 * DFF_ + cg0; const f32x4 w0 = *(const f32x4*)cw, w1 = *(const f32x4*)(cw + DFF_), w2 = *(const f32x4*)(cw + 2 * DFF_);
  const f32x4 cb = *(const f32x4*)(p.conv_b + (size_t)layer * DFF_ + cg0);
  bf16_t* act = (bf16_t*)(p.ws + O_ACT);
#pragma unroll 2
  for (int itr = 0; itr < 8; ++itr) {
    const int i = (tid >> 4) + 16 * itr, s = s0 + i;
    if (i >= 2 && s < S_) {
      const f32x4 u0 = *(const f32x4*)(U + (i - 2) * LDU + c4), u1 = *(const f32x4*)(U + (i - 1) * LDU + c4), u2 = *(const f32x4*)(U + i * LDU + c4), vv = *(const f32x4*)(V + i * LDU + c4);
      float o[4];
#pragma unroll
      for (int r = 0; r < 4; ++r) { const float uc = w0[r] * u0[r] + w1[r] * u1[r] + w2[r] * u2[r] + cb[r]; o[r] = uc * sigmoidf_(uc) * vv[r]; }
      *(u32x2*)(act + ((size_t)b * S_ + s) * DFF_ + cg0) = (u32x2){pk2(o[0], o[1]), pk2(o[2], o[3])};
    }
  }
  __syncthreads();
}
DI void phase_g(const Params& p, int layer, unsigned char* smem) {
  xcd_tiles(PG_MT, 44, [&](int tmg, int tn) { ffnup_tile(p, layer, tmg / PG_MT, tmg % PG_MT, tn, (bf16_t*)smem); });
}

DI void phase_final(const Params& p) {
  const int lane = TIDX() & 63, wid = TIDX() >> 6;
  for (int it = blockIdx.x; it < T_ / 4; it += gridDim.x) {
    const int t = it * 4 + wid; const float rs = rstd_from16((const float*)(p.ws + O_SSQ) + (size_t)t * 16, 1.f / 1024.f);
    float* xr = p.out + (size_t)t * D_;
#pragma unroll
    for (int c = 0; c < 4; ++c) { const int k = c * 256 + lane * 4; const f32x4 v = *(const f32x4*)(xr + k), gv = *(const f32x4*)(p.final_norm + k); *(f32x4*)(xr + k) = v * rs * gv; }
  }
}


#define XB_TMO      128
#define XB_XCNT(j)  (256  + 64 * (j))
#define XB_XSUB(j)  (1280 + 64 * (j))
#define XB_XGEN(j)  (2304 + 64 * (j))
#define XB_TOP      3328
#define XB_TOPGEN   3392
#define XCD_BAR_WORDS 3456
#define XB_SPIN_CAP (1u << 22)
#define LAS __attribute__((address_space(3)))
DI unsigned xb_ld(unsigned* p)              { return __hip_atomic_load(p, __ATOMIC_RELAXED, __HIP_MEMORY_SCOPE_AGENT); }
DI unsigned xb_add(unsigned* p, unsigned v) { return __hip_atomic_fetch_add(p, v, __ATOMIC_RELAXED, __HIP_MEMORY_SCOPE_AGENT); }
DI unsigned xb_xcc_id() { return (unsigned)__builtin_amdgcn_s_getreg((3 << 11) | 20) & 0xFu; }
#define XB_SPIN(cond, bar) do { unsigned _sp = 0; while (cond) { __builtin_amdgcn_s_sleep(1); \
    if ((++_sp & 255u) == 0u) { if (xb_ld(&(bar)[XB_TMO])) break; if (_sp > XB_SPIN_CAP) { atomicAdd(&(bar)[XB_TMO], 1u); break; } } } } while (0)
struct XcdBarrier { unsigned* bar; unsigned x; volatile LAS unsigned* st; };
DI XcdBarrier xcd_barrier_post(unsigned* bar, volatile LAS unsigned* st) {
  XcdBarrier b; b.bar = bar; b.x = xb_xcc_id(); b.st = st;
  if (threadIdx.x == 0) (void)xb_add(&bar[XB_XCNT(b.x)], 1u);
  return b;
}
DI void xcd_barrier_complete(unsigned* bar, unsigned x, unsigned& nloc, unsigned& nx) {
  const unsigned G = gridDim.x * gridDim.y * gridDim.z;
  unsigned sum, cnt, mine, sp = 0u;
  for (;;) {
    sum = 0u; cnt = 0u; mine = 0u;
#pragma unroll
    for (unsigned j = 0; j < 16; ++j) { const unsigned c = xb_ld(&bar[XB_XCNT(j)]); sum += c; cnt += (c > 0u) ? 1u : 0u; mine = (j == x) ? c : mine; }
    if (sum == G) break;
    __builtin_amdgcn_s_sleep(1);
    if ((++sp & 255u) == 0u) { if (xb_ld(&bar[XB_TMO])) break; if (sp > XB_SPIN_CAP) { atomicAdd(&bar[XB_TMO], 1u); break; } }
  }
  nloc = mine > 0u ? mine : 1u; nx = cnt > 0u ? cnt : 1u;
}
DI void xcd_barrier(const XcdBarrier& b) {
  asm volatile("s_waitcnt vmcnt(0)" ::: "memory");
  __syncthreads();
  if (threadIdx.x == 0) {
    unsigned* bar = b.bar;
    __builtin_amdgcn_s_waitcnt(0);
    unsigned nloc = b.st[0], nx = b.st[1];
    if (nloc == 0u) { xcd_barrier_complete(bar, b.x, nloc, nx); b.st[0] = nloc; b.st[1] = nx; }
    const unsigned old = xb_add(&bar[XB_XSUB(b.x)], 1u);
    const unsigned gen = old / nloc;
    if (old + 1u == (gen + 1u) * nloc) {
      __builtin_amdgcn_fence(__ATOMIC_RELEASE, "agent");
      asm volatile("s_waitcnt vmcnt(0)" ::: "memory");
      const unsigned og = xb_add(&bar[XB_TOP], 1u);
      const unsigned tg = og / nx;
      if (og + 1u == (tg + 1u) * nx) xb_add(&bar[XB_TOPGEN], 1u);
      else XB_SPIN(xb_ld(&bar[XB_TOPGEN]) == tg, bar);
      __builtin_amdgcn_fence(__ATOMIC_ACQUIRE, "agent");
      xb_add(&bar[XB_XGEN(b.x)], 1u);
      asm volatile("s_waitcnt vmcnt(0)" ::: "memory");
    } else {
      XB_SPIN(xb_ld(&bar[XB_XGEN(b.x)]) == gen, bar);
      __builtin_amdgcn_fence(__ATOMIC_ACQUIRE, "agent");
      asm volatile("s_waitcnt vmcnt(0)" ::: "memory");
    }
  }
  __syncthreads();
}
DI void run_phase(const Params& p, int ph, unsigned char* smem) {
  if (ph == 0) { phase_prep(p, smem); return; }
  if (ph == 17) { phase_final(p); return; }
  const int layer = (ph - 1) >> 3, s = (ph - 1) & 7;
#ifdef PROBE_DUP
  if ((PROBE_DUP >> s) & 1) {
    switch (s) { case 0: phase_inproj(p, layer, smem); break; case 1: phase_b(p, layer, smem); break; case 2: phase_c(p, smem); break; case 4: phase_e(p, layer, smem); break; case 6: phase_g(p, layer, smem); break; default: break; }
    __syncthreads();
  }
#endif
  switch (s) {
    case 0: phase_inproj(p, layer, smem); break;
    case 1: phase_b(p, layer, smem); break;
    case 2: phase_c(p, smem); break;
    case 3: phase_d(p, smem); break;
    case 4: phase_e(p, layer, smem); break;
    case 5: phase_f(p, layer, smem); break;
    case 6: phase_g(p, layer, smem); break;
    default: phase_h(p, layer, smem); break;
  }
}
constexpr int N_PHASES = 18;

#if ONE_LAUNCH
template <int PH> DI void run_all(const Params& p, unsigned char* smem, cg::grid_group& grid, const XcdBarrier& xb) {
  run_phase(p, PH, smem);
  if constexpr (PH + 1 < N_PHASES) {
    if constexpr (PH == 0) grid.sync(); else xcd_barrier(xb);
    run_all<PH + 1>(p, smem, grid, xb);
  }
}
__global__ void __launch_bounds__(256, 2) mega_kernel(Params p) {
  __shared__ __attribute__((aligned(16))) unsigned char smem[SMEM_BYTES];
  __shared__ uint4 xb_words;
  if (threadIdx.x == 0) xb_words = make_uint4(0u, 0u, 0u, 0u);
  __syncthreads();
  const XcdBarrier xb = xcd_barrier_post((unsigned*)(p.ws + O_BAR), (volatile LAS unsigned*)&xb_words);
  cg::grid_group grid = cg::this_grid();
  run_all<0>(p, smem, grid, xb);
}
#else
template <int PH> __global__ void __launch_bounds__(256, 2) phase_kernel(Params p) {
  __shared__ __attribute__((aligned(16))) unsigned char smem[SMEM_BYTES];
  run_phase(p, PH, smem);
}
template <int PH> static void launch_phases(const Params& p, hipStream_t stream) {
  hipLaunchKernelGGL((phase_kernel<PH>), dim3(1024), dim3(256), 0, stream, p);
  if constexpr (PH + 1 < N_PHASES) launch_phases<PH + 1>(p, stream);
}
#endif

extern "C" void kernel_launch(void* const* d_in, const int* in_sizes, int n_in, void* d_out, int out_size, void* d_ws, size_t ws_size, hipStream_t stream) {
  if (ws_size < O_END || n_in < 25) { fprintf(stderr, "workspace too small: %zu < %zu\n", ws_size, (size_t)O_END); return; }
  Params p{};
  p.x = (const float*)d_in[0]; p.pos = (const int*)d_in[1]; p.mix_norm = (const float*)d_in[2]; p.w_in = (const float*)d_in[3]; p.b_forget = (const float*)d_in[4];
  p.pe_k = (const float*)d_in[5]; p.w1_k = (const float*)d_in[6]; p.w2_k = (const float*)d_in[7]; p.pe_v = (const float*)d_in[8]; p.w1_v = (const float*)d_in[9]; p.w2_v = (const float*)d_in[10];
  p.q_norm = (const float*)d_in[11]; p.w_uq = (const float*)d_in[12]; p.kv_norm = (const float*)d_in[13]; p.w_ukv = (const float*)d_in[14];
  p.wbr_nsa = (const float*)d_in[15]; p.wbr_fox = (const float*)d_in[16]; p.wbr_mla = (const float*)d_in[17]; p.w_out = (const float*)d_in[18];
  p.ffn_norm = (const float*)d_in[19]; p.w_up = (const float*)d_in[20]; p.conv_w = (const float*)d_in[21]; p.conv_b = (const float*)d_in[22]; p.w_down = (const float*)d_in[23]; p.final_norm = (const float*)d_in[24];
  p.out = (float*)d_out; p.ws = (unsigned char*)d_ws;
#if ONE_LAUNCH
  static int grid_blocks = 0;
  if (!grid_blocks) {
    int dev = 0, cus = 0, per_cu = 0;
    hipGetDevice(&dev); hipDeviceGetAttribute(&cus, hipDeviceAttributeMultiprocessorCount, dev);
    hipOccupancyMaxActiveBlocksPerMultiprocessor(&per_cu, mega_kernel, 256, 0);
    if (per_cu > 2) per_cu = 2;
    grid_blocks = cus * per_cu;
  }
  hipMemsetAsync(p.ws + O_BAR, 0, XCD_BAR_WORDS * 4, stream);
  void* args[] = {&p};
  hipError_t e = hipLaunchCooperativeKernel((void*)mega_kernel, dim3(grid_blocks), dim3(256), args, 0, stream);
  if (e != hipSuccess) fprintf(stderr, "cooperative launch failed: %s (grid %d)\n", hipGetErrorString(e), grid_blocks);
#else
  launch_phases<0>(p, stream);
#endif
}
```

Baseline: 7.287 ms.

## Enlarge GEMM tiles to 256x256 with 512-thread blocks, one block per CU

Moves the persistent megakernel from 256-thread blocks (two per CU) to 512-thread blocks with double the shared memory, one per CU. GEMM tiles grow from 128x128 to 256x256, and the k-loop becomes a single-register-set double buffer. Outputs are staged through LDS for coalesced nontemporal stores, and the FFN-up epilogue and column maps are rewritten to match. Compressed K/V workspace layouts also change. The aim is more operand reuse per tile and fewer tile iterations, at the cost of halved block-level parallelism, higher register pressure and larger tail imbalance.

```diff
diff --git a/kernel.hip b/kernel.hip
--- a/kernel.hip
+++ b/kernel.hip
@@ -7,6 +7,7 @@
 
 #ifndef ONE_LAUNCH
 #define ONE_LAUNCH 1
+
 #endif
 
 #define DI __device__ __forceinline__
@@ -73,8 +74,9 @@
 constexpr size_t O_GATES = al256(O_CEND > O_ONSA + (size_t)T_ * 512 * 2 ? O_CEND : O_ONSA + (size_t)T_ * 512 * 2);
 constexpr size_t O_LOGF = al256(O_GATES + (size_t)T_ * 24 * 4);
 constexpr size_t O_F2 = al256(O_LOGF + (size_t)T_ * 8 * 4);
-constexpr size_t O_KCP = al256(O_F2 + (size_t)T_ * 8 * 4);
-constexpr size_t O_SEL = al256(O_KCP + (size_t)2 * 2 * 4096 * 64 * 4);
+constexpr size_t O_KC = al256(O_F2 + (size_t)T_ * 8 * 4);
+constexpr size_t O_VCT = al256(O_KC + (size_t)NB_ * 2 * 256 * 64 * 2);
+constexpr size_t O_SEL = al256(O_VCT + (size_t)NB_ * 2 * 256 * 64 * 2);
 constexpr size_t O_END = al256(O_SEL + (size_t)NB_ * 2 * S_ * 8);
 
 struct Params {
@@ -86,7 +88,8 @@
   float* out; unsigned char* ws;
 };
 
-constexpr int SMEM_BYTES = 73728;
+constexpr int NTHR = 512;
+constexpr int SMEM_BYTES = 147456;
 
 DI int TIDX() { int t = (int)threadIdx.x; asm volatile("" : "+v"(t)); return t; }
 DI unsigned pk2(float lo, float hi) { f32x2 v = {lo, hi}; return __builtin_bit_cast(unsigned, __builtin_convertvector(v, bfx2)); }
@@ -104,70 +107,61 @@
 }
 
 constexpr int LDT = 72;
-template <int NJ> struct GemmLds { static constexpr int BN = 32 * NJ; static constexpr int A_ELEMS = 128 * LDT, B_ELEMS = BN * LDT, STAGE = A_ELEMS + B_ELEMS; };
-
-template <int NJ, bool SWAP, class AP, class BP>
-DI void gemm_main(f32x4 (&acc)[4][NJ], const AP& ap, int a_kstep, const BP& bp, int b_kstep, int nk, bf16_t* smem) {
-  typedef GemmLds<NJ> L;
-  constexpr int CB = L::BN / 32;
-  const int tid = TIDX(), lane = tid & 63, wid = tid >> 6, wm = wid >> 1, wn = wid & 1, l15 = lane & 15, quad = lane >> 4;
-  unsigned pa[4], pb[CB]; bool oka[4];
-#pragma unroll
-  for (int i = 0; i < 4; ++i) { const int c = tid + 256 * i; pa[i] = ap(c >> 3) + (c & 7) * 8; oka[i] = ap.ok(c >> 3); }
-#pragma unroll
-  for (int i = 0; i < CB; ++i) { const int c = tid + 256 * i; pb[i] = bp(c >> 3) + (c & 7) * 8; }
-  u32x4 ra[2][4], rb[2][CB];
-  auto gload = [&](int kt, auto setc) {
-    constexpr int st = decltype(setc)::value;
+template <int MI, int NJ> struct GemmLds { static constexpr int BM = 32 * MI, BN = 64 * NJ, A_ELEMS = BM * LDT, B_ELEMS = BN * LDT, STAGE = A_ELEMS + B_ELEMS; };
+
+template <int MI, int NJ, bool SWAP, class AP, class BP>
+DI void gemm_main(f32x4 (&acc)[MI][NJ], const AP& ap, int a_kstep, const BP& bp, int b_kstep, int nk, bf16_t* smem) {
+  typedef GemmLds<MI, NJ> L;
+  constexpr int CA = MI / 2, CB = NJ;
+  const int tid = TIDX(), lane = tid & 63, wid = tid >> 6, wm = wid >> 2, wn = wid & 3, l15 = lane & 15, quad = lane >> 4;
+  unsigned pa[CA], pb[CB]; bool oka[CA];
+#pragma unroll
+  for (int i = 0; i < CA; ++i) { const int c = tid + NTHR * i; pa[i] = ap(c >> 3) + (c & 7) * 8; oka[i] = ap.ok(c >> 3); }
+#pragma unroll
+  for (int i = 0; i < CB; ++i) { const int c = tid + NTHR * i; pb[i] = bp(c >> 3) + (c & 7) * 8; }
+  u32x4 ra[CA], rb[CB];
+  auto gload = [&](int kt) {
     const bf16_t* ab = ap.base + (size_t)kt * a_kstep; const bf16_t* bb = bp.base + (size_t)kt * b_kstep;
 #pragma unroll
-    for (int i = 0; i < 4; ++i) ra[st][i] = *(const u32x4*)(ab + pa[i]);
-#pragma unroll
-    for (int i = 0; i < CB; ++i) rb[st][i] = *(const u32x4*)(bb + pb[i]);
+    for (int i = 0; i < CA; ++i) ra[i] = *(const u32x4*)(ab + pa[i]);
+#pragma unroll
+    for (int i = 0; i < CB; ++i) rb[i] = *(const u32x4*)(bb + pb[i]);
   };
-  auto sstore = [&](int buf, auto setc) {
-    constexpr int st = decltype(setc)::value;
+  auto sstore = [&](int buf) {
     bf16_t* As = smem + buf * L::STAGE; bf16_t* Bs = As + L::A_ELEMS;
 #pragma unroll
-    for (int i = 0; i < 4; ++i) { const int c = tid + 256 * i; *(u32x4*)(As + (c >> 3) * LDT + (c & 7) * 8) = oka[i] ? ra[st][i] : (u32x4){0u, 0u, 0u, 0u}; }
-#pragma unroll
-    for (int i = 0; i < CB; ++i) { const int c = tid + 256 * i; *(u32x4*)(Bs + (c >> 3) * LDT + (c & 7) * 8) = rb[st][i]; }
+    for (int i = 0; i < CA; ++i) { const int c = tid + NTHR * i; *(u32x4*)(As + (c >> 3) * LDT + (c & 7) * 8) = oka[i] ? ra[i] : (u32x4){0u, 0u, 0u, 0u}; }
+#pragma unroll
+    for (int i = 0; i < CB; ++i) { const int c = tid + NTHR * i; *(u32x4*)(Bs + (c >> 3) * LDT + (c & 7) * 8) = rb[i]; }
   };
-  auto compute = [&](int buf) {
-    const bf16_t* As = smem + buf * L::STAGE + (wm * 64 + l15) * LDT + quad * 8;
+  gload(0); sstore(0); __syncthreads();
+#pragma unroll 1
+  for (int kt = 0; kt < nk; ++kt) {
+    const int buf = kt & 1;
+    gload(kt + 1 < nk ? kt + 1 : nk - 1);
+    __builtin_amdgcn_sched_barrier(0);
+    const bf16_t* As = smem + buf * L::STAGE + (wm * 16 * MI + l15) * LDT + quad * 8;
     const bf16_t* Bs = smem + buf * L::STAGE + L::A_ELEMS + (wn * 16 * NJ + l15) * LDT + quad * 8;
 #pragma unroll
     for (int ks = 0; ks < 2; ++ks) {
-      bf16x8 a[4];
-#pragma unroll
-      for (int i = 0; i < 4; ++i) a[i] = *(const bf16x8*)(As + i * 16 * LDT + ks * 32);
-#pragma unroll
-      for (int j = 0; j < NJ; ++j) {
-        const bf16x8 b = *(const bf16x8*)(Bs + j * 16 * LDT + ks * 32);
-#pragma unroll
-        for (int i = 0; i < 4; ++i) acc[i][j] = SWAP ? mfma16(b, a[i], acc[i][j]) : mfma16(a[i], b, acc[i][j]);
-      }
-    }
-  };
-  typedef std::integral_constant<int, 0> S0; typedef std::integral_constant<int, 1> S1;
-  gload(0, S0{}); gload(1, S1{});
-  sstore(0, S0{}); __syncthreads();
-  for (int kt = 0; kt < nk; kt += 2) {
-    if (kt + 2 < nk) gload(kt + 2, S0{});
-    __builtin_amdgcn_sched_barrier(0);
-    compute(0);
-    sstore(1, S1{});
+      if (MI * NJ >= 32 && ks == 1) asm volatile("" ::: "memory");
+      bf16x8 b[NJ];
+#pragma unroll
+      for (int j = 0; j < NJ; ++j) b[j] = *(const bf16x8*)(Bs + j * 16 * LDT + ks * 32);
+#pragma unroll
+      for (int i = 0; i < MI; ++i) {
+        const bf16x8 a = *(const bf16x8*)(As + i * 16 * LDT + ks * 32);
+#pragma unroll
+        for (int j = 0; j < NJ; ++j) acc[i][j] = SWAP ? mfma16(b[j], a, acc[i][j]) : mfma16(a, b[j], acc[i][j]);
+      }
+    }
+    sstore(buf ^ 1);
     __syncthreads();
-    if (kt + 3 < nk) gload(kt + 3, S1{});
-    __builtin_amdgcn_sched_barrier(0);
-    compute(1);
-    if (kt + 2 < nk) sstore(0, S0{});
-    __syncthreads();
-  }
-}
-template <int NJ> DI void zero_acc(f32x4 (&acc)[4][NJ]) {
-#pragma unroll
-  for (int i = 0; i < 4; ++i)
+  }
+}
+template <int MI, int NJ> DI void zero_acc(f32x4 (&acc)[MI][NJ]) {
+#pragma unroll
+  for (int i = 0; i < MI; ++i)
 #pragma unroll
     for (int j = 0; j < NJ; ++j) acc[i][j] = (f32x4){0.f, 0.f, 0.f, 0.f};
 }
@@ -183,9 +177,13 @@
     body(xcd * MPX + mg * 8 + mi, tn);
   }
 }
+
 DI int map_col(int map, int n) {
   if (map == 0) return n;
   if (map == 1) {
+    if (n < 896) return n;
+    if (n < 1024) return 1024 + (n - 896);
+    if (n < 1152) return 896 + (n - 1024);
     if (n < 1280) return n;
     if (n < 2816) return 1304 + (n - 1280);
     if (n < 3200) return 2848 + (n - 2816);
@@ -196,7 +194,7 @@
     if (c < 64) return 3488 + (c - 32);
     return -1;
   }
-  if (map == 2) { const int j = n >> 7, c = n & 127; return c < 64 ? j * 64 + c : DFF_ + j * 64 + (c - 64); }
+  if (map == 2) { const int j = n >> 8, c = n & 255; return c < 128 ? j * 128 + c : DFF_ + j * 128 + (c - 128); }
   if (map == 3) { return n < 512 ? (n >> 6) * 128 + (n & 63) : ((n - 512) >> 6) * 128 + 64 + ((n - 512) & 63); }
   return n;
 }
@@ -205,19 +203,19 @@
   const int ntn = j.N >> 6, tk = tile / ntn, tn = tile % ntn, tid = TIDX();
   const int n = tn * 64 + (tid & 63); const int sc = map_col(j.map, n);
 #pragma unroll 4
-  for (int i = 0; i < 16; ++i) {
-    const int kk = (tid >> 6) + 4 * i, k = tk * 64 + kk;
+  for (int i = 0; i < 8; ++i) {
+    const int kk = (tid >> 6) + 8 * i, k = tk * 64 + kk;
     float v = sc >= 0 ? j.src[(size_t)k * j.ld + j.off + sc] : 0.f;
     if (j.scale) v *= j.scale[k];
     lds[kk * 65 + (tid & 63)] = v;
   }
   __syncthreads();
-  const int nn = tid >> 2, k0 = (tid & 3) * 16;
-  unsigned w[8];
-#pragma unroll
-  for (int e = 0; e < 8; ++e) w[e] = pk2(lds[(k0 + 2 * e) * 65 + nn], lds[(k0 + 2 * e + 1) * 65 + nn]);
+  const int nn = tid >> 3, k0 = (tid & 7) * 8;
+  unsigned w[4];
+#pragma unroll
+  for (int e = 0; e < 4; ++e) w[e] = pk2(lds[(k0 + 2 * e) * 65 + nn], lds[(k0 + 2 * e + 1) * 65 + nn]);
   bf16_t* d = j.dst + (size_t)(tn * 64 + nn) * j.K + tk * 64 + k0;
-  *(u32x4*)d = (u32x4){w[0], w[1], w[2], w[3]}; *(u32x4*)(d + 8) = (u32x4){w[4], w[5], w[6], w[7]};
+  *(u32x4*)d = (u32x4){w[0], w[1], w[2], w[3]};
   __syncthreads();
 }
 DI WJob get_wjob(const Params& p, int layer, int id) {
@@ -241,8 +239,8 @@
   return j;
 }
 constexpr int WTILES_LAYER = (int)(W_LAYER / 4096);
-constexpr int P0_XITEMS = T_ / 32;
-constexpr int P0_ROPE_ITEMS = T_ / 256;
+constexpr int P0_XITEMS = T_ / 64;
+constexpr int P0_ROPE_ITEMS = T_ / NTHR;
 constexpr int P0_ITEMS = 2 * WTILES_LAYER + 4 + P0_ROPE_ITEMS + P0_XITEMS;
 
 DI void xg_rows(const float* x, const float* g, bf16_t* xg, float* ssq, int row0) {
@@ -271,15 +269,17 @@
     i -= 2 * WTILES_LAYER;
     if (i < 4) {
       const int layer = i >> 1, kv = i & 1, c = TIDX();
-      const float* pe = (kv ? p.pe_v : p.pe_k) + (size_t)layer * 2048; const float* w1 = (kv ? p.w1_v : p.w1_k) + (size_t)layer * 2048 * 256;
-      float s = 0.f;
-      for (int kk = 0; kk < 2048; ++kk) s += pe[kk] * w1[(size_t)kk * 256 + c];
-      ((float*)(p.ws + O_BIAS1))[(layer * 2 + kv) * 256 + c] = s;
+      if (c < 256) {
+        const float* pe = (kv ? p.pe_v : p.pe_k) + (size_t)layer * 2048; const float* w1 = (kv ? p.w1_v : p.w1_k) + (size_t)layer * 2048 * 256;
+        float s = 0.f;
+        for (int kk = 0; kk < 2048; ++kk) s += pe[kk] * w1[(size_t)kk * 256 + c];
+        ((float*)(p.ws + O_BIAS1))[(layer * 2 + kv) * 256 + c] = s;
+      }
       continue;
     }
     i -= 4;
     if (i < P0_ROPE_ITEMS) {
-      const int t = i * 256 + TIDX(); const float fp = (float)p.pos[t];
+      const int t = i * NTHR + TIDX(); const float fp = (float)p.pos[t];
       float* r8 = (float*)(p.ws + O_ROPE8) + (size_t)t * 16; float* r16 = (float*)(p.ws + O_ROPE16) + (size_t)t * 32;
       for (int f = 0; f < 24; ++f) {
         const int half = f < 8 ? 8 : 16, idx = f < 8 ? f : f - 8;
@@ -292,118 +292,127 @@
       continue;
     }
     i -= P0_ROPE_ITEMS;
-    xg_rows(p.x, p.mix_norm, (bf16_t*)(p.ws + O_XG), (float*)(p.ws + O_SSQ), i * 32);
-  }
-}
-
+    xg_rows(p.x, p.mix_norm, (bf16_t*)(p.ws + O_XG), (float*)(p.ws + O_SSQ), i * 64);
+  }
+}
+
+DI void store4(bf16_t* dst, const f32x4& v, float s) { *(u32x2*)dst = (u32x2){pk2(v[0] * s, v[1] * s), pk2(v[2] * s, v[3] * s)}; }
+constexpr int STG_LD = 72, STG_WAVE = 128 * 72;
+DI void stage4(bf16_t* stg, int row, int col, const f32x4& v, float s) { *(u32x2*)(stg + row * STG_LD + col) = (u32x2){pk2(v[0] * s, v[1] * s), pk2(v[2] * s, v[3] * s)}; }
+template <int ROWS, int COLS, int LD> DI void stage_out(const bf16_t* stg, bf16_t* dst, size_t ld, int lane) {
+  asm volatile("s_waitcnt lgkmcnt(0)" ::: "memory");
+  constexpr int CPR = COLS / 8, IT = ROWS * CPR / 64;
+#pragma unroll
+  for (int it = 0; it < IT; ++it) {
+    const int idx = it * 64 + lane, r = idx / CPR, c = idx % CPR;
+    __builtin_nontemporal_store(*(const u32x4*)(stg + r * LD + c * 8), (u32x4*)(dst + (size_t)r * ld + c * 8));
+  }
+}
 template <bool SWAP> DI void inproj_tile(const Params& p, int layer, int tm, int tn, bf16_t* smem) {
   const bf16_t* wl = (const bf16_t*)(p.ws + O_W) + (size_t)layer * W_LAYER;
-  f32x4 acc[4][4]; zero_acc<4>(acc);
-  RowPtr ap{(const bf16_t*)(p.ws + O_XG) + (size_t)tm * 128 * D_, (size_t)D_}, bp{wl + W_IN + (size_t)tn * 128 * D_, (size_t)D_};
-  gemm_main<4, SWAP>(acc, ap, 64, bp, 64, 16, smem);
-  const int lane = TIDX() & 63, wid = TIDX() >> 6, wm = wid >> 1, wn = wid & 1, l15 = lane & 15, quad = lane >> 4;
+  f32x4 acc[8][4]; zero_acc<8, 4>(acc);
+  RowPtr ap{(const bf16_t*)(p.ws + O_XG) + (size_t)tm * 256 * D_, (size_t)D_}, bp{wl + W_IN + (size_t)tn * 256 * D_, (size_t)D_};
+  gemm_main<8, 4, SWAP>(acc, ap, 64, bp, 64, 16, smem);
+  const int lane = TIDX() & 63, wid = TIDX() >> 6, wm = wid >> 2, wn = wid & 3, l15 = lane & 15, quad = lane >> 4;
   const float* ssq = (const float*)(p.ws + O_SSQ);
+  bf16_t* stg = smem + wid * STG_WAVE;
+  const int trow0 = tm * 256 + wm * 128;
   if constexpr (!SWAP) {
-    bf16_t* dst; int hh;
-    if (tn == 7) { dst = (bf16_t*)(p.ws + O_VSLCT); hh = 2; } else if (tn == 9) { dst = (bf16_t*)(p.ws + O_VWINT); hh = 2; } else { dst = (bf16_t*)(p.ws + O_FOXVT); hh = 8; }
-    const int hbase = (tn >= 18 ? (tn - 18) * 2 : 0) + wn;
-#pragma unroll
-    for (int i = 0; i < 4; ++i) {
-      const int t0 = tm * 128 + wm * 64 + i * 16 + quad * 4; const int b = t0 >> 12, s = t0 & 4095;
+    bf16_t* dst; int hh, hd;
+    if (tn == 4) { dst = (bf16_t*)(p.ws + (wn < 2 ? O_VSLCT : O_VWINT)); hh = 2; hd = wn & 1; } else { dst = (bf16_t*)(p.ws + O_FOXVT); hh = 8; hd = (tn - 9) * 4 + wn; }
+    constexpr int VLD = 136;
+#pragma unroll
+    for (int i = 0; i < 8; ++i) {
+      const int t0 = trow0 + i * 16 + quad * 4;
       float rs[4];
 #pragma unroll
       for (int r = 0; r < 4; ++r) rs[r] = rstd_from16(ssq + (size_t)(t0 + r) * 16, 1.f / 1024.f);
 #pragma unroll
-      for (int j = 0; j < 4; ++j) {
-        const int d = j * 16 + l15;
-        *(u32x2*)(dst + ((size_t)(b * hh + hbase) * 64 + d) * S_ + s) = (u32x2){pk2(acc[i][j][0] * rs[0], acc[i][j][1] * rs[1]), pk2(acc[i][j][2] * rs[2], acc[i][j][3] * rs[3])};
-      }
-    }
-    return;
+      for (int j = 0; j < 4; ++j)
+        *(u32x2*)(stg + (j * 16 + l15) * VLD + i * 16 + quad * 4) = (u32x2){pk2(acc[i][j][0] * rs[0], acc[i][j][1] * rs[1]), pk2(acc[i][j][2] * rs[2], acc[i][j][3] * rs[3])};
+    }
+    const int b = trow0 >> 12, s0 = trow0 & 4095;
+    stage_out<64, 128, VLD>(stg, dst + ((size_t)(b * hh + hd) * 64) * S_ + s0, (size_t)S_, lane);
   } else {
-#pragma unroll
-    for (int i = 0; i < 4; ++i) {
-      const int t = tm * 128 + wm * 64 + i * 16 + l15; const float rs = rstd_from16(ssq + (size_t)t * 16, 1.f / 1024.f);
-      const int cw = wn * 64 + quad * 4;
-      if (tn < 4 || (tn >= 10 && tn < 14)) {
-        bf16_t* dst = (bf16_t*)(p.ws + (tn < 4 ? O_NSAQ : O_FOXQ)) + (size_t)t * 512 + (tn < 4 ? tn : tn - 10) * 128 + cw; const float sc = rs * QS64_;
-#pragma unroll
-        for (int j = 0; j < 4; ++j) *(u32x2*)(dst + j * 16) = (u32x2){pk2(acc[i][j][0] * sc, acc[i][j][1] * sc), pk2(acc[i][j][2] * sc, acc[i][j][3] * sc)};
-      } else if (tn == 4 || tn == 5) {
-        bf16_t* dst = (bf16_t*)(p.ws + O_KVCMP) + (size_t)t * 256 + (tn - 4) * 128 + cw;
-#pragma unroll
-        for (int j = 0; j < 4; ++j) *(u32x2*)(dst + j * 16) = (u32x2){pk2(acc[i][j][0] * rs, acc[i][j][1] * rs), pk2(acc[i][j][2] * rs, acc[i][j][3] * rs)};
-      } else if (tn == 6 || tn == 8) {
-        bf16_t* dst = (bf16_t*)(p.ws + (tn == 6 ? O_KSLC : O_KWIN)) + (size_t)t * 128 + cw;
-        const float* rp = (const float*)(p.ws + O_ROPE8) + (size_t)t * 16 + (quad & 1) * 8;
-        float v[4], o[4];
-#pragma unroll
-        for (int r = 0; r < 4; ++r) { v[r] = acc[i][0][r] * rs; o[r] = __shfl_xor(v[r], 32); }
-#pragma unroll
-        for (int r = 0; r < 4; ++r) { const float cs = rp[2 * r], sn = rp[2 * r + 1]; v[r] = quad < 2 ? v[r] * cs - o[r] * sn : v[r] * cs + o[r] * sn; }
-        *(u32x2*)(dst) = (u32x2){pk2(v[0], v[1]), pk2(v[2], v[3])};
-#pragma unroll
-        for (int j = 1; j < 4; ++j) *(u32x2*)(dst + j * 16) = (u32x2){pk2(acc[i][j][0] * rs, acc[i][j][1] * rs), pk2(acc[i][j][2] * rs, acc[i][j][3] * rs)};
-      } else if (tn >= 14 && tn < 18) {
-        bf16_t* dst = (bf16_t*)(p.ws + O_FOXK) + (size_t)t * 512 + (tn - 14) * 128 + cw;
-#pragma unroll
-        for (int j = 0; j < 4; ++j) *(u32x2*)(dst + j * 16) = (u32x2){pk2(acc[i][j][0] * rs, acc[i][j][1] * rs), pk2(acc[i][j][2] * rs, acc[i][j][3] * rs)};
-      } else if (tn >= 22 && tn < 27) {
-        const bool isq = tn < 25; const int ct = isq ? tn - 22 : tn - 25;
-        bf16_t* dst = isq ? (bf16_t*)(p.ws + O_CQ) + (size_t)t * 384 + ct * 128 + cw : (bf16_t*)(p.ws + O_CKV) + (size_t)t * 256 + ct * 128 + cw;
-        float s = 0.f;
-#pragma unroll
-        for (int j = 0; j < 4; ++j) {
-          const float a0 = acc[i][j][0] * rs, a1 = acc[i][j][1] * rs, a2 = acc[i][j][2] * rs, a3 = acc[i][j][3] * rs;
-          s += a0 * a0 + a1 * a1 + a2 * a2 + a3 * a3;
-          *(u32x2*)(dst + j * 16) = (u32x2){pk2(a0, a1), pk2(a2, a3)};
+    const int slab = tn * 4 + wn;
+    if (slab == 54) {
+#pragma unroll
+      for (int i = 0; i < 8; ++i) {
+        const int t = trow0 + i * 16 + l15; const float rs = rstd_from16(ssq + (size_t)t * 16, 1.f / 1024.f);
+        float* gt = (float*)(p.ws + O_GATES) + (size_t)t * 24; float* lf = (float*)(p.ws + O_LOGF) + (size_t)t * 8;
+#pragma unroll
+        for (int r = 0; r < 4; ++r) gt[quad * 4 + r] = sigmoidf_(acc[i][0][r] * rs);
+        if (quad < 2) {
+#pragma unroll
+          for (int r = 0; r < 4; ++r) gt[16 + quad * 4 + r] = sigmoidf_(acc[i][1][r] * rs);
+        } else {
+#pragma unroll
+          for (int r = 0; r < 4; ++r) { const int h = (quad - 2) * 4 + r; const float xx = acc[i][1][r] * rs + p.b_forget[layer * 8 + h]; lf[h] = fminf(xx, 0.f) - log1pf(__expf(-fabsf(xx))); }
         }
-        s += __shfl_xor(s, 16); s += __shfl_xor(s, 32);
-        if (quad == 0) ((float*)(p.ws + O_CSSQ))[(size_t)t * 16 + (isq ? 0 : 8) + ct * 2 + wn] = s;
-      } else if (tn == 27) {
-        if (wn == 0) {
-          float* gt = (float*)(p.ws + O_GATES) + (size_t)t * 24; float* lf = (float*)(p.ws + O_LOGF) + (size_t)t * 8;
-#pragma unroll
-          for (int r = 0; r < 4; ++r) gt[quad * 4 + r] = sigmoidf_(acc[i][0][r] * rs);
-          if (quad < 2) {
-#pragma unroll
-            for (int r = 0; r < 4; ++r) gt[16 + quad * 4 + r] = sigmoidf_(acc[i][1][r] * rs);
-          } else {
-#pragma unroll
-            for (int r = 0; r < 4; ++r) { const int h = (quad - 2) * 4 + r; const float xx = acc[i][1][r] * rs + p.b_forget[layer * 8 + h]; lf[h] = fminf(xx, 0.f) - log1pf(__expf(-fabsf(xx))); }
-          }
-          const float* rp = (const float*)(p.ws + O_ROPE16) + (size_t)t * 32 + quad * 8; float o1[4], o2[4];
-#pragma unroll
-          for (int r = 0; r < 4; ++r) { const float cs = rp[2 * r], sn = rp[2 * r + 1], x1 = acc[i][2][r] * rs, x2 = acc[i][3][r] * rs; o1[r] = x1 * cs - x2 * sn; o2[r] = x2 * cs + x1 * sn; }
-          bf16_t* kp = (bf16_t*)(p.ws + O_MLAKPE) + (size_t)t * 32 + quad * 4;
-          *(u32x2*)kp = (u32x2){pk2(o1[0], o1[1]), pk2(o1[2], o1[3])}; *(u32x2*)(kp + 16) = (u32x2){pk2(o2[0], o2[1]), pk2(o2[2], o2[3])};
+        const float* rp = (const float*)(p.ws + O_ROPE16) + (size_t)t * 32 + quad * 8; float o1[4], o2[4];
+#pragma unroll
+        for (int r = 0; r < 4; ++r) { const float cs = rp[2 * r], sn = rp[2 * r + 1], x1 = acc[i][2][r] * rs, x2 = acc[i][3][r] * rs; o1[r] = x1 * cs - x2 * sn; o2[r] = x2 * cs + x1 * sn; }
+        bf16_t* kp = (bf16_t*)(p.ws + O_MLAKPE) + (size_t)t * 32 + quad * 4;
+        *(u32x2*)kp = (u32x2){pk2(o1[0], o1[1]), pk2(o1[2], o1[3])}; *(u32x2*)(kp + 16) = (u32x2){pk2(o2[0], o2[1]), pk2(o2[2], o2[3])};
+      }
+    } else if (slab != 55) {
+      bf16_t* dbuf; int dld, dcol, kind = 0; float qs = 1.f; int cslot = 0;
+      if (slab < 8) { dbuf = (bf16_t*)(p.ws + O_NSAQ); dld = 512; dcol = slab * 64; qs = QS64_; }
+      else if (slab < 12) { dbuf = (bf16_t*)(p.ws + O_KVCMP); dld = 256; dcol = (slab - 8) * 64; }
+      else if (slab < 16) { dbuf = (bf16_t*)(p.ws + (slab < 14 ? O_KSLC : O_KWIN)); dld = 128; dcol = (slab & 1) * 64; kind = 1; }
+      else if (slab < 28) { dbuf = (bf16_t*)(p.ws + O_FOXQ); dld = 512; dcol = (slab - 20) * 64; qs = QS64_; }
+      else if (slab < 36) { dbuf = (bf16_t*)(p.ws + O_FOXK); dld = 512; dcol = (slab - 28) * 64; }
+      else if (slab < 50) { dbuf = (bf16_t*)(p.ws + O_CQ); dld = 384; dcol = (slab - 44) * 64; kind = 2; cslot = slab - 44; }
+      else { dbuf = (bf16_t*)(p.ws + O_CKV); dld = 256; dcol = (slab - 50) * 64; kind = 2; cslot = 8 + slab - 50; }
+#pragma unroll
+      for (int i = 0; i < 8; ++i) {
+        const int row = i * 16 + l15, t = trow0 + row; const float rs = rstd_from16(ssq + (size_t)t * 16, 1.f / 1024.f) * qs;
+        if (kind == 1) {
+          const float* rp = (const float*)(p.ws + O_ROPE8) + (size_t)t * 16 + (quad & 1) * 8;
+          f32x4 v, o;
+#pragma unroll
+          for (int r = 0; r < 4; ++r) { v[r] = acc[i][0][r] * rs; o[r] = __shfl_xor(v[r], 32); }
+#pragma unroll
+          for (int r = 0; r < 4; ++r) { const float cs = rp[2 * r], sn = rp[2 * r + 1]; v[r] = quad < 2 ? v[r] * cs - o[r] * sn : v[r] * cs + o[r] * sn; }
+          stage4(stg, row, quad * 4, v, 1.f);
+        } else stage4(stg, row, quad * 4, acc[i][0], rs);
+#pragma unroll
+        for (int j = 1; j < 4; ++j) stage4(stg, row, j * 16 + quad * 4, acc[i][j], rs);
+        if (kind == 2) {
+          float s = 0.f;
+#pragma unroll
+          for (int j = 0; j < 4; ++j) { const f32x4 a = acc[i][j] * rs; s += a[0] * a[0] + a[1] * a[1] + a[2] * a[2] + a[3] * a[3]; }
+          s += __shfl_xor(s, 16); s += __shfl_xor(s, 32);
+          if (quad == 0) ((float*)(p.ws + O_CSSQ))[(size_t)t * 16 + cslot] = s;
         }
       }
-    }
-  }
-}
-constexpr int PA_ITEMS = 256 * 28;
+      stage_out<128, 64, STG_LD>(stg, dbuf + (size_t)trow0 * dld + dcol, (size_t)dld, lane);
+    }
+  }
+  __syncthreads();
+}
 DI void phase_inproj(const Params& p, int layer, unsigned char* smem) {
-  xcd_tiles(32, 28, [&](int tm, int tn) {
-    const bool vt = (tn == 7 || tn == 9 || (tn >= 18 && tn < 22));
+  xcd_tiles(16, 14, [&](int tm, int tn) {
+    const bool vt = (tn == 4 || tn == 9 || tn == 10);
     if (vt) inproj_tile<false>(p, layer, tm, tn, (bf16_t*)smem); else inproj_tile<true>(p, layer, tm, tn, (bf16_t*)smem);
   });
 }
 
-template <bool SWAP> DI void mlaup_tile(const Params& p, int layer, int tm, int tn, bf16_t* smem) {
+template <int KIND> DI void mlaup_tile(const Params& p, int layer, int tm, int tn, bf16_t* smem) {
   const bf16_t* wl = (const bf16_t*)(p.ws + O_W) + (size_t)layer * W_LAYER;
-  f32x4 acc[4][4]; zero_acc<4>(acc);
-  const bool isq = tn < 6; const int K = isq ? 384 : 256;
-  RowPtr ap{isq ? (const bf16_t*)(p.ws + O_CQ) + (size_t)tm * 128 * 384 : (const bf16_t*)(p.ws + O_CKV) + (size_t)tm * 128 * 256, (size_t)K};
-  RowPtr bp{isq ? wl + W_UQ + (size_t)tn * 128 * 384 : wl + W_UKV + (size_t)(tn - 6) * 128 * 256, (size_t)K};
-  gemm_main<4, SWAP>(acc, ap, 64, bp, 64, K / 64, smem);
-  const int lane = TIDX() & 63, wid = TIDX() >> 6, wm = wid >> 1, wn = wid & 1, l15 = lane & 15, quad = lane >> 4;
+  f32x4 acc[8][4]; zero_acc<8, 4>(acc);
+  constexpr int K = KIND == 0 ? 384 : 256;
+  RowPtr ap{KIND == 0 ? (const bf16_t*)(p.ws + O_CQ) + (size_t)tm * 256 * 384 : (const bf16_t*)(p.ws + O_CKV) + (size_t)tm * 256 * 256, (size_t)K};
+  RowPtr bp{KIND == 0 ? wl + W_UQ + (size_t)tn * 256 * 384 : wl + W_UKV + (size_t)(tn - 3) * 256 * 256, (size_t)K};
+  gemm_main<8, 4, KIND != 2>(acc, ap, 64, bp, 64, K / 64, smem);
+  const int lane = TIDX() & 63, wid = TIDX() >> 6, wm = wid >> 2, wn = wid & 3, l15 = lane & 15, quad = lane >> 4;
   const float* cssq = (const float*)(p.ws + O_CSSQ);
-  if constexpr (!SWAP) {
-    bf16_t* dst = (bf16_t*)(p.ws + O_MLAVT); const int h = (tn - 10) * 2 + wn;
-#pragma unroll
-    for (int i = 0; i < 4; ++i) {
-      const int t0 = tm * 128 + wm * 64 + i * 16 + quad * 4; const int b = t0 >> 12, s = t0 & 4095; float rs[4];
+  if constexpr (KIND == 2) {
+    bf16_t* dst = (bf16_t*)(p.ws + O_MLAVT); const int h = (tn - 5) * 4 + wn;
+#pragma unroll
+    for (int i = 0; i < 8; ++i) {
+      asm volatile("" ::: "memory");
+      const int t0 = tm * 256 + wm * 128 + i * 16 + quad * 4; const int b = t0 >> 12, s = t0 & 4095; float rs[4];
 #pragma unroll
       for (int r = 0; r < 4; ++r) { const float* c = cssq + (size_t)(t0 + r) * 16 + 8; rs[r] = rsqrtf((c[0] + c[1] + c[2] + c[3]) * (1.f / 256.f) + EPS_); }
 #pragma unroll
@@ -412,31 +421,33 @@
         *(u32x2*)(dst + ((size_t)(b * 8 + h) * 64 + d) * S_ + s) = (u32x2){pk2(acc[i][j][0] * rs[0], acc[i][j][1] * rs[1]), pk2(acc[i][j][2] * rs[2], acc[i][j][3] * rs[3])};
       }
     }
+  } else if constexpr (KIND == 1) {
+#pragma unroll
+    for (int i = 0; i < 8; ++i) {
+      asm volatile("" ::: "memory");
+      const int t = tm * 256 + wm * 128 + i * 16 + l15; const float* c = cssq + (size_t)t * 16;
+      const float rs = rsqrtf((c[8] + c[9] + c[10] + c[11]) * (1.f / 256.f) + EPS_);
+      bf16_t* dst = (bf16_t*)(p.ws + O_MLAKN) + (size_t)t * 512 + (tn - 3) * 256 + wn * 64 + quad * 4;
+#pragma unroll
+      for (int j = 0; j < 4; ++j) store4(dst + j * 16, acc[i][j], rs);
+    }
   } else {
-#pragma unroll
-    for (int i = 0; i < 4; ++i) {
-      const int t = tm * 128 + wm * 64 + i * 16 + l15; const float* c = cssq + (size_t)t * 16;
-      if (isq) {
-        const float rs = rsqrtf((c[0] + c[1] + c[2] + c[3] + c[4] + c[5]) * (1.f / 384.f) + EPS_) * QS96_;
-        const int n0 = tn * 128 + wn * 64; bf16_t* dst = (bf16_t*)(p.ws + O_MLAQ) + (size_t)t * 768 + n0 + quad * 4;
+    const int n0 = tn * 256 + wn * 64, ph = n0 % 96;
+#pragma unroll
+    for (int i = 0; i < 8; ++i) {
+      asm volatile("" ::: "memory");
+      const int t = tm * 256 + wm * 128 + i * 16 + l15; const float* c = cssq + (size_t)t * 16;
+      const float rs = rsqrtf((c[0] + c[1] + c[2] + c[3] + c[4] + c[5]) * (1.f / 384.f) + EPS_) * QS96_;
+      bf16_t* dst = (bf16_t*)(p.ws + O_MLAQ) + (size_t)t * 768 + n0 + quad * 4;
+      f32x4 v0 = acc[i][0] * rs, v1 = acc[i][1] * rs, v2 = acc[i][2] * rs, v3 = acc[i][3] * rs;
+      if (ph != 0) {
         const float* rp = (const float*)(p.ws + O_ROPE16) + (size_t)t * 32 + quad * 8;
-#pragma unroll
-        for (int j = 0; j < 4; ++j) {
-          const int c0 = (n0 + j * 16) % 96;
-          if (c0 < 64) { *(u32x2*)(dst + j * 16) = (u32x2){pk2(acc[i][j][0] * rs, acc[i][j][1] * rs), pk2(acc[i][j][2] * rs, acc[i][j][3] * rs)}; }
-          else if (c0 == 64 && j < 3) {
-            float o1[4], o2[4];
-#pragma unroll
-            for (int r = 0; r < 4; ++r) { const float cs = rp[2 * r], sn = rp[2 * r + 1], x1 = acc[i][j][r] * rs, x2 = acc[i][j < 3 ? j + 1 : j][r] * rs; o1[r] = x1 * cs - x2 * sn; o2[r] = x2 * cs + x1 * sn; }
-            *(u32x2*)(dst + j * 16) = (u32x2){pk2(o1[0], o1[1]), pk2(o1[2], o1[3])}; *(u32x2*)(dst + j * 16 + 16) = (u32x2){pk2(o2[0], o2[1]), pk2(o2[2], o2[3])};
-          }
-        }
-      } else {
-        const float rs = rsqrtf((c[8] + c[9] + c[10] + c[11]) * (1.f / 256.f) + EPS_);
-        bf16_t* dst = (bf16_t*)(p.ws + O_MLAKN) + (size_t)t * 512 + (tn - 6) * 128 + wn * 64 + quad * 4;
-#pragma unroll
-        for (int j = 0; j < 4; ++j) *(u32x2*)(dst + j * 16) = (u32x2){pk2(acc[i][j][0] * rs, acc[i][j][1] * rs), pk2(acc[i][j][2] * rs, acc[i][j][3] * rs)};
-      }
+        const f32x4 x1 = ph == 64 ? v0 : v2, x2 = ph == 64 ? v1 : v3; f32x4 o1, o2;
+#pragma unroll
+        for (int r = 0; r < 4; ++r) { const float cs = rp[2 * r], sn = rp[2 * r + 1]; o1[r] = x1[r] * cs - x2[r] * sn; o2[r] = x2[r] * cs + x1[r] * sn; }
+        if (ph == 64) { v0 = o1; v1 = o2; } else { v2 = o1; v3 = o2; }
+      }
+      store4(dst, v0, 1.f); store4(dst + 16, v1, 1.f); store4(dst + 32, v2, 1.f); store4(dst + 48, v3, 1.f);
     }
   }
 }
@@ -444,20 +455,20 @@
   DI unsigned operator()(int r) const { int R = r0 + r; if (R >= 4080) R = 0; const int b = R / 510, rem = R - b * 510, n = rem >> 1, g = rem & 1; return (unsigned)(b * S_ + 16 * n) * 256u + g * 64; }
   DI bool ok(int r) const { return r0 + r < 4080; } };
 DI void compress_item(const Params& p, int layer, int item, bf16_t* smem) {
-  const int kv = item >> 6, nh = (item >> 5) & 1, tm = item & 31;
+  const int kv = item >> 4, tm = item & 15;
   const bf16_t* wl = (const bf16_t*)(p.ws + O_W) + (size_t)layer * W_LAYER;
-  f32x4 acc[4][4]; zero_acc<4>(acc);
-  CmpRowPtr ap{(const bf16_t*)(p.ws + O_KVCMP) + kv * 128, tm * 128};
-  RowPtr bp{wl + (kv ? W_1V : W_1K) + (size_t)nh * 128 * 2048, (size_t)2048};
-  gemm_main<4, true>(acc, ap, 256, bp, 64, 32, smem);
-  const int lane = TIDX() & 63, wid = TIDX() >> 6, wm = wid >> 1, wn = wid & 1, l15 = lane & 15, quad = lane >> 4;
-  constexpr int LDH = 136; bf16_t* H = smem;
-  const float* b1 = (const float*)(p.ws + O_BIAS1) + (layer * 2 + kv) * 256 + nh * 128;
-#pragma unroll
-  for (int i = 0; i < 4; ++i)
+  f32x4 acc[8][4]; zero_acc<8, 4>(acc);
+  CmpRowPtr ap{(const bf16_t*)(p.ws + O_KVCMP) + kv * 128, tm * 256};
+  RowPtr bp{wl + (kv ? W_1V : W_1K), (size_t)2048};
+  gemm_main<8, 4, true>(acc, ap, 256, bp, 64, 32, smem);
+  const int lane = TIDX() & 63, wid = TIDX() >> 6, wm = wid >> 2, wn = wid & 3, l15 = lane & 15, quad = lane >> 4;
+  constexpr int LDH = 264; bf16_t* H = smem;
+  const float* b1 = (const float*)(p.ws + O_BIAS1) + (layer * 2 + kv) * 256;
+#pragma unroll
+  for (int i = 0; i < 8; ++i)
 #pragma unroll
     for (int j = 0; j < 4; ++j) {
-      const int row = wm * 64 + i * 16 + l15, col = wn * 64 + j * 16 + quad * 4; const f32x4 bv = *(const f32x4*)(b1 + col);
+      const int row = wm * 128 + i * 16 + l15, col = wn * 64 + j * 16 + quad * 4; const f32x4 bv = *(const f32x4*)(b1 + col);
       *(u32x2*)(H + row * LDH + col) = (u32x2){pk2(gelu_tanh(acc[i][j][0] + bv[0]), gelu_tanh(acc[i][j][1] + bv[1])), pk2(gelu_tanh(acc[i][j][2] + bv[2]), gelu_tanh(acc[i][j][3] + bv[3]))};
     }
   __syncthreads();
@@ -466,9 +477,9 @@
   for (int i = 0; i < 2; ++i)
 #pragma unroll
     for (int j = 0; j < 4; ++j) a2[i][j] = (f32x4){0.f, 0.f, 0.f, 0.f};
-  const bf16_t* w2 = wl + (kv ? W_2V : W_2K) + nh * 128;
-#pragma unroll
-  for (int ks = 0; ks < 4; ++ks) {
+  const bf16_t* w2 = wl + (kv ? W_2V : W_2K);
+#pragma unroll
+  for (int ks = 0; ks < 8; ++ks) {
     bf16x8 a[2], b[4];
 #pragma unroll
     for (int i = 0; i < 2; ++i) a[i] = *(const bf16x8*)(H + (wid * 32 + i * 16 + l15) * LDH + ks * 32 + quad * 8);
@@ -479,56 +490,68 @@
 #pragma unroll
       for (int j = 0; j < 4; ++j) a2[i][j] = mfma16(a[i], b[j], a2[i][j]);
   }
-  float* kcp = (float*)(p.ws + O_KCP) + (size_t)(kv * 2 + nh) * 4096 * 64;
+  bf16_t* kc = (bf16_t*)(p.ws + O_KC); bf16_t* vct = (bf16_t*)(p.ws + O_VCT);
 #pragma unroll
   for (int i = 0; i < 2; ++i)
 #pragma unroll
-    for (int j = 0; j < 4; ++j)
-#pragma unroll
-      for (int r = 0; r < 4; ++r) { const int R = tm * 128 + wid * 32 + i * 16 + quad * 4 + r; kcp[(size_t)R * 64 + j * 16 + l15] = a2[i][j][r]; }
+    for (int r = 0; r < 4; ++r) {
+      const int R = tm * 256 + wid * 32 + i * 16 + quad * 4 + r;
+      if (R < 4080) {
+        const int b = R / 510, rem = R - b * 510, n = rem >> 1, g = rem & 1;
+#pragma unroll
+        for (int j = 0; j < 4; ++j) {
+          const int d = j * 16 + l15; const bf16_t v = f2bf(a2[i][j][r]);
+          if (kv == 0) kc[((size_t)(b * 2 + g) * 256 + n) * 64 + d] = v; else vct[((size_t)(b * 2 + g) * 64 + d) * 256 + n] = v;
+        }
+      }
+    }
   __syncthreads();
 }
 DI void foxscan_item(const Params& p, int item, float* lds) {
   const int b = item >> 3, h = item & 7, tid = TIDX();
-  const float* lf = (const float*)(p.ws + O_LOGF) + (size_t)b * S_ * 8 + h; float v[16]; float s = 0.f;
-#pragma unroll
-  for (int i = 0; i < 16; ++i) { s += lf[(size_t)(tid * 16 + i) * 8]; v[i] = s; }
+  const float* lf = (const float*)(p.ws + O_LOGF) + (size_t)b * S_ * 8 + h; float v[8]; float s = 0.f;
+#pragma unroll
+  for (int i = 0; i < 8; ++i) { s += lf[(size_t)(tid * 8 + i) * 8]; v[i] = s; }
   lds[tid] = s; __syncthreads();
   float off = 0.f;
   for (int i = 0; i < tid; ++i) off += lds[i];
-  float* F2 = (float*)(p.ws + O_F2) + (size_t)(b * 8 + h) * S_ + tid * 16;
-#pragma unroll
-  for (int i = 0; i < 16; ++i) F2[i] = -(off + v[i]) * LOG2E_;
-  __syncthreads();
-}
-constexpr int PB_ITEMS = 128 + 64 + 256 * 14;
+  float* F2 = (float*)(p.ws + O_F2) + (size_t)(b * 8 + h) * S_ + tid * 8;
+#pragma unroll
+  for (int i = 0; i < 8; ++i) F2[i] = -(off + v[i]) * LOG2E_;
+  __syncthreads();
+}
 DI void phase_b(const Params& p, int layer, unsigned char* smem) {
-  for (int it = blockIdx.x; it < 192; it += gridDim.x) {
-    if (it < 128) compress_item(p, layer, it, (bf16_t*)smem);
-    else foxscan_item(p, it - 128, (float*)smem);
-  }
-  xcd_tiles(32, 14, [&](int tm, int tn) { if (tn >= 10) mlaup_tile<false>(p, layer, tm, tn, (bf16_t*)smem); else mlaup_tile<true>(p, layer, tm, tn, (bf16_t*)smem); });
+  for (int it = blockIdx.x; it < 96; it += gridDim.x) {
+    if (it < 32) compress_item(p, layer, it, (bf16_t*)smem);
+    else foxscan_item(p, it - 32, (float*)smem);
+  }
+  xcd_tiles(16, 7, [&](int tm, int tn) {
+    if (tn >= 5) mlaup_tile<2>(p, layer, tm, tn, (bf16_t*)smem); else if (tn >= 3) mlaup_tile<1>(p, layer, tm, tn, (bf16_t*)smem); else mlaup_tile<0>(p, layer, tm, tn, (bf16_t*)smem);
+  });
 }
 
 constexpr int KC_LD = 72, VC_LD = 264;
 DI void cmp_item(const Params& p, int item, unsigned char* smem_) {
-  const int b = item >> 7, g = (item >> 6) & 1, tt = item & 63, t0 = tt * 64;
+  const int b = item >> 6, g = (item >> 5) & 1, tt = item & 31, t0 = tt * 128;
   const int tid = TIDX(), lane = tid & 63, wid = tid >> 6, l15 = lane & 15, quad = lane >> 4;
   bf16_t* kcs = (bf16_t*)smem_;
   bf16_t* vcs = kcs + 256 * KC_LD;
   float* imps = (float*)smem_;
-  const int nmax = (t0 + 32) >> 4;
-  const int nsub = t0 == 0 && false ? 0 : ((nmax >> 4) + 1);
+  const int nmax = (t0 + 96) >> 4;
+  const int nsub = (nmax >> 4) + 1;
   {
-    const float* k0 = (const float*)(p.ws + O_KCP), *k1 = k0 + (size_t)4096 * 64, *v0 = k0 + (size_t)2 * 4096 * 64, *v1 = k0 + (size_t)3 * 4096 * 64;
+    const bf16_t* kcg = (const bf16_t*)(p.ws + O_KC) + (size_t)(b * 2 + g) * 256 * 64; const bf16_t* vcg = (const bf16_t*)(p.ws + O_VCT) + (size_t)(b * 2 + g) * 64 * 256;
     const int nrows = ((nsub + 1) & ~1) * 16;
-    for (int e = tid; e < nrows * 16; e += 256) {
-      const int n = e >> 4, d4 = (e & 15) * 4;
-      f32x4 kk = {0.f, 0.f, 0.f, 0.f}, vv = {0.f, 0.f, 0.f, 0.f};
-      if (n < 255) { const size_t R = (size_t)(b * 510 + n * 2 + g) * 64 + d4; kk = *(const f32x4*)(k0 + R) + *(const f32x4*)(k1 + R); vv = *(const f32x4*)(v0 + R) + *(const f32x4*)(v1 + R); }
-      *(u32x2*)(kcs + n * KC_LD + d4) = (u32x2){pk2(kk[0], kk[1]), pk2(kk[2], kk[3])};
-#pragma unroll
-      for (int r = 0; r < 4; ++r) vcs[(d4 + r) * VC_LD + n] = f2bf(vv[r]);
+    for (int e = tid; e < nrows * 8; e += NTHR) {
+      const int n = e >> 3, dc = (e & 7) * 8;
+      *(u32x4*)(kcs + n * KC_LD + dc) = n < 255 ? *(const u32x4*)(kcg + (size_t)n * 64 + dc) : (u32x4){0u, 0u, 0u, 0u};
+    }
+    const int ncs = nrows >> 3;
+    for (int e = tid; e < 64 * ncs; e += NTHR) {
+      const int d = e / ncs, nc = (e - d * ncs) * 8;
+      u32x4 v = *(const u32x4*)(vcg + (size_t)d * 256 + nc);
+      if (nc + 8 > 255) v[3] &= 0x0000ffffu;
+      *(u32x4*)(vcs + d * VC_LD + nc) = v;
     }
   }
   __syncthreads();
@@ -588,7 +611,7 @@
     const float g0 = gts[head * 3 + 0];
     bf16_t* op = (bf16_t*)(p.ws + O_ONSA) + trow * 512 + head * 64 + quad * 4;
 #pragma unroll
-    for (int j = 0; j < 4; ++j) *(u32x2*)(op + j * 16) = (u32x2){pk2(oacc[j][0] * g0, oacc[j][1] * g0), pk2(oacc[j][2] * g0, oacc[j][3] * g0)};
+    for (int j = 0; j < 4; ++j) store4(op + j * 16, oacc[j], g0);
   }
   __syncthreads();
   float* myimp = imps + wid * 1024 + l15 * 64;
@@ -615,11 +638,11 @@
   }
   __syncthreads();
 }
-constexpr int PC_ITEMS = NB_ * 2 * 64;
+constexpr int PC_ITEMS = NB_ * 2 * 32;
 DI void phase_c(const Params& p, unsigned char* smem) { for (int it = blockIdx.x; it < PC_ITEMS; it += gridDim.x) cmp_item(p, it, smem); }
 
 enum { M_FOX = 0, M_MLA = 1, M_WIN = 2, M_SLC = 3 };
-template <int MODE> struct ACfg { static constexpr int DQK = MODE == M_MLA ? 96 : 64, KLD = DQK + 8, KCH = DQK / 8 * 64 / 256, K_ELEMS = 64 * KLD, V_ELEMS = 64 * 72, STAGE = K_ELEMS + V_ELEMS + 128; };
+template <int MODE> struct ACfg { static constexpr int DQK = MODE == M_MLA ? 96 : 64, KLD = DQK + 8, NKC = DQK / 8 * 64, KCH = (NKC + NTHR - 1) / NTHR, K_ELEMS = 64 * KLD, V_ELEMS = 64 * 72, STAGE = K_ELEMS + V_ELEMS + 128; };
 struct AState { f32x16 o[2]; float m, l; };
 
 template <int MODE>
@@ -628,32 +651,34 @@
                    int tq, u64 mysel, bf16_t* smem) {
   typedef ACfg<MODE> C;
   const int tid = TIDX(), lane = tid & 63, l31 = lane & 31, half = lane >> 5;
-  u32x4 rk[C::KCH], rv[2]; float rf = 0.f;
+  u32x4 rk[C::KCH], rv; float rf = 0.f;
   auto gload = [&](int j) {
     const int k0 = j * 64;
 #pragma unroll
     for (int i = 0; i < C::KCH; ++i) {
-      const int c = tid + 256 * i;
-      if constexpr (MODE == M_MLA) { const int key = c / 12, dc = c % 12; rk[i] = dc < 8 ? *(const u32x4*)(kbase + (size_t)(k0 + key) * kld + dc * 8) : *(const u32x4*)(kpe + (size_t)(k0 + key) * 32 + (dc - 8) * 8); }
-      else { const int key = c >> 3, dc = c & 7; rk[i] = *(const u32x4*)(kbase + (size_t)(k0 + key) * kld + dc * 8); }
-    }
-#pragma unroll
-    for (int i = 0; i < 2; ++i) { const int c = tid + 256 * i, d = c >> 3, kc = c & 7; rv[i] = *(const u32x4*)(vtbase + (size_t)d * S_ + k0 + kc * 8); }
+      const int c = tid + NTHR * i;
+      if (c < C::NKC) {
+        if constexpr (MODE == M_MLA) { const int key = c / 12, dc = c % 12; rk[i] = dc < 8 ? *(const u32x4*)(kbase + (size_t)(k0 + key) * kld + dc * 8) : *(const u32x4*)(kpe + (size_t)(k0 + key) * 32 + (dc - 8) * 8); }
+        else { const int key = c >> 3, dc = c & 7; rk[i] = *(const u32x4*)(kbase + (size_t)(k0 + key) * kld + dc * 8); }
+      }
+    }
+    { const int d = tid >> 3, kc = tid & 7; rv = *(const u32x4*)(vtbase + (size_t)d * S_ + k0 + kc * 8); }
     if constexpr (MODE == M_FOX) { if (tid < 64) rf = fbias[k0 + tid]; }
   };
   auto sstore = [&](int buf) {
     bf16_t* Ks = smem + buf * C::STAGE; bf16_t* Vs = Ks + C::K_ELEMS;
 #pragma unroll
     for (int i = 0; i < C::KCH; ++i) {
-      const int c = tid + 256 * i;
-      if constexpr (MODE == M_MLA) { const int key = c / 12, dc = c % 12; *(u32x4*)(Ks + key * C::KLD + dc * 8) = rk[i]; }
-      else { const int key = c >> 3, dc = c & 7; *(u32x4*)(Ks + key * C::KLD + dc * 8) = rk[i]; }
-    }
-#pragma unroll
-    for (int i = 0; i < 2; ++i) {
-      const int c = tid + 256 * i, d = c >> 3, kc = c & 7, cgp = kc >> 1, a = kc & 1;
+      const int c = tid + NTHR * i;
+      if (c < C::NKC) {
+        if constexpr (MODE == M_MLA) { const int key = c / 12, dc = c % 12; *(u32x4*)(Ks + key * C::KLD + dc * 8) = rk[i]; }
+        else { const int key = c >> 3, dc = c & 7; *(u32x4*)(Ks + key * C::KLD + dc * 8) = rk[i]; }
+      }
+    }
+    {
+      const int d = tid >> 3, kc = tid & 7, cgp = kc >> 1, a = kc & 1;
       bf16_t* dst = Vs + d * 72 + cgp * 16 + 4 * a;
-      *(u32x2*)dst = (u32x2){rv[i][0], rv[i][1]}; *(u32x2*)(dst + 8) = (u32x2){rv[i][2], rv[i][3]};
+      *(u32x2*)dst = (u32x2){rv[0], rv[1]}; *(u32x2*)(dst + 8) = (u32x2){rv[2], rv[3]};
     }
     if constexpr (MODE == M_FOX) { if (tid < 64) ((float*)(Vs + C::V_ELEMS))[tid] = rf; }
   };
@@ -738,14 +763,14 @@
 
 template <int MODE> DI void dense_attn_item(const Params& p, int b, int h, int qt, bf16_t* smem) {
   const int lane = TIDX() & 63, wid = TIDX() >> 6, l31 = lane & 31, half = lane >> 5;
-  const int t0 = qt * 128, tq = t0 + wid * 32 + l31; const size_t trow = (size_t)b * S_ + tq;
+  const int t0 = qt * 256, tq = t0 + wid * 32 + l31; const size_t trow = (size_t)b * S_ + tq;
   constexpr int NQ = ACfg<MODE>::DQK / 16;
   bf16x8 qf[NQ];
   const bf16_t* qp = MODE == M_FOX ? (const bf16_t*)(p.ws + O_FOXQ) + trow * 512 + h * 64 : (const bf16_t*)(p.ws + O_MLAQ) + trow * 768 + h * 96;
 #pragma unroll
   for (int ks = 0; ks < NQ; ++ks) qf[ks] = *(const bf16x8*)(qp + ks * 16 + half * 8);
   AState st; astate_init(st);
-  const u64 tmask = lowbits(2 * qt + 2), wmask = lowbits(((t0 + wid * 32 + 31) >> 6) + 1);
+  const u64 tmask = lowbits(4 * qt + 4), wmask = lowbits(((t0 + wid * 32 + 31) >> 6) + 1);
   if constexpr (MODE == M_FOX)
     flash_pass<M_FOX>(st, qf, tmask, wmask, (const bf16_t*)(p.ws + O_FOXK) + (size_t)b * S_ * 512 + h * 64, 512, nullptr,
                       (const bf16_t*)(p.ws + O_FOXVT) + (size_t)(b * 8 + h) * 64 * S_, (const float*)(p.ws + O_F2) + (size_t)(b * 8 + h) * S_, tq, 0ull, smem);
@@ -764,7 +789,7 @@
 }
 DI void nsa_attn_item(const Params& p, int b, int g, int qt, bf16_t* smem) {
   const int lane = TIDX() & 63, wid = TIDX() >> 6, l31 = lane & 31, half = lane >> 5;
-  const int t0 = qt * 32, tq = t0 + l31, head = g * 4 + wid; const size_t trow = (size_t)b * S_ + tq;
+  const int t0 = qt * 64, tw0 = t0 + (wid >> 2) * 32, tq = tw0 + l31, head = g * 4 + (wid & 3); const size_t trow = (size_t)b * S_ + tq;
   bf16x8 qf[4];
   const bf16_t* qp = (const bf16_t*)(p.ws + O_NSAQ) + trow * 512 + head * 64;
 #pragma unroll
@@ -793,9 +818,9 @@
   f32x16 res[2];
   {
     AState st; astate_init(st);
-    const int first = t0 >= 511 ? (t0 - 511) >> 6 : 0;
-    const u64 tmask = lowbits(cur + 1) & ~lowbits(first);
-    flash_pass<M_WIN>(st, qf, tmask, tmask, (const bf16_t*)(p.ws + O_KWIN) + (size_t)b * S_ * 128 + g * 64, 128, nullptr,
+    const int first = t0 >= 511 ? (t0 - 511) >> 6 : 0, firstw = tw0 >= 511 ? (tw0 - 511) >> 6 : 0;
+    const u64 tmask = lowbits(cur + 1) & ~lowbits(first), wmask = lowbits(cur + 1) & ~lowbits(firstw);
+    flash_pass<M_WIN>(st, qf, tmask, wmask, (const bf16_t*)(p.ws + O_KWIN) + (size_t)b * S_ * 128 + g * 64, 128, nullptr,
                       (const bf16_t*)(p.ws + O_VWINT) + (size_t)(b * 2 + g) * 64 * S_, nullptr, tq, 0ull, smem);
     const float l = st.l + __shfl_xor(st.l, 32), sc = gts[2] / fmaxf(l, 1e-30f);
 #pragma unroll
@@ -803,10 +828,12 @@
   }
   {
     AState st; astate_init(st);
-    const u64 mysel = ((const u64*)(p.ws + O_SEL))[(size_t)(b * 2 + g) * S_ + tq];
-    unsigned lo = (unsigned)mysel, hi = (unsigned)(mysel >> 32);
-#pragma unroll
-    for (int o = 16; o >= 1; o >>= 1) { lo |= __shfl_xor(lo, o); hi |= __shfl_xor(hi, o); }
+    const u64* selp = (const u64*)(p.ws + O_SEL) + (size_t)(b * 2 + g) * S_;
+    const u64 mysel = selp[tq];
+    const u64 m64 = selp[t0 + lane];
+    unsigned lo = (unsigned)m64, hi = (unsigned)(m64 >> 32);
+#pragma unroll
+    for (int o = 32; o >= 1; o >>= 1) { lo |= __shfl_xor(lo, o); hi |= __shfl_xor(hi, o); }
     const u64 um = (((u64)(unsigned)__builtin_amdgcn_readfirstlane(hi) << 32) | (u64)(unsigned)__builtin_amdgcn_readfirstlane(lo)) & lowbits(cur + 1);
     flash_pass<M_SLC>(st, qf, um, um, (const bf16_t*)(p.ws + O_KSLC) + (size_t)b * S_ * 128 + g * 64, 128, nullptr,
                       (const bf16_t*)(p.ws + O_VSLCT) + (size_t)(b * 2 + g) * 64 * S_, nullptr, tq, mysel, smem);
@@ -825,49 +852,48 @@
       *(u32x2*)(op + d) = (u32x2){pk2(res[dt][4 * g4] + c0, res[dt][4 * g4 + 1] + c1), pk2(res[dt][4 * g4 + 2] + c2, res[dt][4 * g4 + 3] + c3)};
     }
 }
-constexpr int PD_ITEMS = 32 * 192;
+constexpr int PD_ITEMS = 16 * 192;
 DI void phase_d(const Params& p, unsigned char* smem) {
   for (int it = blockIdx.x; it < PD_ITEMS; it += gridDim.x) {
-    const int r = it / 192, w = it % 192, qt = 31 - r;
+    const int r = it / 192, w = it % 192, qt = 15 - r;
     if (w < 64) dense_attn_item<M_MLA>(p, w >> 3, w & 7, qt, (bf16_t*)smem);
     else if (w < 128) dense_attn_item<M_FOX>(p, (w - 64) >> 3, (w - 64) & 7, qt, (bf16_t*)smem);
     else { const int i = w - 128, bg = i & 15, q4 = i >> 4; nsa_attn_item(p, bg >> 1, bg & 1, qt * 4 + q4, (bf16_t*)smem); }
   }
 }
 
-constexpr int PE_ITEMS = 256 * 16;
 DI void merge_tile(const Params& p, int layer, int tm, int tn, bf16_t* smem) {
   const bf16_t* wl = (const bf16_t*)(p.ws + O_W) + (size_t)layer * W_LAYER;
-  const int lane = TIDX() & 63, wid = TIDX() >> 6, wm = wid >> 1, wn = wid & 1, l15 = lane & 15, quad = lane >> 4;
-  f32x4 mg[4][2]; zero_acc<2>(mg);
-  unsigned* gsp = (unsigned*)((unsigned char*)smem + 2 * GemmLds<2>::STAGE * 2) + TIDX();
+  const int lane = TIDX() & 63, wid = TIDX() >> 6, wm = wid >> 2, wn = wid & 3, l15 = lane & 15, quad = lane >> 4;
+  f32x4 mg[4][2]; zero_acc<4, 2>(mg);
+  unsigned* gsp = (unsigned*)((unsigned char*)smem + 2 * GemmLds<4, 2>::STAGE * 2) + TIDX();
 #pragma unroll 1
   for (int br = 0; br < 3; ++br) {
     {
-      f32x4 ga[4][2]; zero_acc<2>(ga);
-      RowPtr ap{(const bf16_t*)(p.ws + O_XG) + (size_t)tm * 128 * D_, (size_t)D_}, bp{wl + W_G + ((size_t)br * 1024 + tn * 64) * D_, (size_t)D_};
-      gemm_main<2, true>(ga, ap, 64, bp, 64, 16, smem);
+      f32x4 ga[4][2]; zero_acc<4, 2>(ga);
+      RowPtr ap{(const bf16_t*)(p.ws + O_XG) + (size_t)tm * 128 * D_, (size_t)D_}, bp{wl + W_G + ((size_t)br * 1024 + tn * 128) * D_, (size_t)D_};
+      gemm_main<4, 2, true>(ga, ap, 64, bp, 64, 16, smem);
 #pragma unroll
       for (int i = 0; i < 4; ++i) {
         const float rs = rstd_from16((const float*)(p.ws + O_SSQ) + (size_t)(tm * 128 + wm * 64 + i * 16 + l15) * 16, 1.f / 1024.f);
 #pragma unroll
         for (int j = 0; j < 2; ++j) {
-          gsp[((i * 2 + j) * 2 + 0) * 256] = pk2(sigmoidf_(ga[i][j][0] * rs), sigmoidf_(ga[i][j][1] * rs));
-          gsp[((i * 2 + j) * 2 + 1) * 256] = pk2(sigmoidf_(ga[i][j][2] * rs), sigmoidf_(ga[i][j][3] * rs));
+          gsp[((i * 2 + j) * 2 + 0) * NTHR] = pk2(sigmoidf_(ga[i][j][0] * rs), sigmoidf_(ga[i][j][1] * rs));
+          gsp[((i * 2 + j) * 2 + 1) * NTHR] = pk2(sigmoidf_(ga[i][j][2] * rs), sigmoidf_(ga[i][j][3] * rs));
         }
       }
     }
-    f32x4 ba[4][2]; zero_acc<2>(ba);
-    RowPtr bp2{wl + (br == 0 ? W_BN : br == 1 ? W_BF : W_BM) + (size_t)tn * 64 * 512, (size_t)512};
+    f32x4 ba[4][2]; zero_acc<4, 2>(ba);
+    RowPtr bp2{wl + (br == 0 ? W_BN : br == 1 ? W_BF : W_BM) + (size_t)tn * 128 * 512, (size_t)512};
     const bf16_t* abase = (const bf16_t*)(p.ws + (br == 0 ? O_ONSA : br == 1 ? O_FOXQ : O_MLAQ));
     const int ald = br == 2 ? 768 : 512;
     RowPtr ap2{abase + (size_t)tm * 128 * ald, (size_t)ald};
-    gemm_main<2, true>(ba, ap2, br == 2 ? 96 : 64, bp2, 64, 8, smem);
+    gemm_main<4, 2, true>(ba, ap2, br == 2 ? 96 : 64, bp2, 64, 8, smem);
 #pragma unroll
     for (int i = 0; i < 4; ++i)
 #pragma unroll
       for (int j = 0; j < 2; ++j) {
-        const unsigned w0 = gsp[((i * 2 + j) * 2 + 0) * 256], w1 = gsp[((i * 2 + j) * 2 + 1) * 256];
+        const unsigned w0 = gsp[((i * 2 + j) * 2 + 0) * NTHR], w1 = gsp[((i * 2 + j) * 2 + 1) * NTHR];
         mg[i][j][0] += bf2f((bf16_t)(w0 & 0xffffu)) * ba[i][j][0];
         mg[i][j][1] += bf2f((bf16_t)(w0 >> 16)) * ba[i][j][1];
         mg[i][j][2] += bf2f((bf16_t)(w1 & 0xffffu)) * ba[i][j][2];
@@ -876,23 +902,23 @@
   }
 #pragma unroll
   for (int i = 0; i < 4; ++i) {
-    bf16_t* dst = (bf16_t*)(p.ws + O_MERGED) + (size_t)(tm * 128 + wm * 64 + i * 16 + l15) * D_ + tn * 64 + wn * 32 + quad * 4;
+    bf16_t* dst = (bf16_t*)(p.ws + O_MERGED) + (size_t)(tm * 128 + wm * 64 + i * 16 + l15) * D_ + tn * 128 + wn * 32 + quad * 4;
 #pragma unroll
     for (int j = 0; j < 2; ++j) *(u32x2*)(dst + j * 16) = (u32x2){pk2(mg[i][j][0], mg[i][j][1]), pk2(mg[i][j][2], mg[i][j][3])};
   }
 }
 DI void phase_e(const Params& p, int layer, unsigned char* smem) {
-  xcd_tiles(32, 16, [&](int tm, int tn) { merge_tile(p, layer, tm, tn, (bf16_t*)smem); });
+  xcd_tiles(32, 8, [&](int tm, int tn) { merge_tile(p, layer, tm, tn, (bf16_t*)smem); });
 }
 
 DI void resid_tile(const Params& p, const bf16_t* A, int K, const bf16_t* W, const float* xold, const float* gnext, int tm, int tn, bf16_t* smem) {
-  f32x4 acc[4][4]; zero_acc<4>(acc);
-  RowPtr ap{A + (size_t)tm * 128 * K, (size_t)K}, bp{W + (size_t)tn * 128 * K, (size_t)K};
-  gemm_main<4, true>(acc, ap, 64, bp, 64, K / 64, smem);
-  const int lane = TIDX() & 63, wid = TIDX() >> 6, wm = wid >> 1, wn = wid & 1, l15 = lane & 15, quad = lane >> 4;
-#pragma unroll
-  for (int i = 0; i < 4; ++i) {
-    const int t = tm * 128 + wm * 64 + i * 16 + l15, c0 = tn * 128 + wn * 64 + quad * 4; float s = 0.f;
+  f32x4 acc[8][4]; zero_acc<8, 4>(acc);
+  RowPtr ap{A + (size_t)tm * 256 * K, (size_t)K}, bp{W + (size_t)tn * 256 * K, (size_t)K};
+  gemm_main<8, 4, true>(acc, ap, 64, bp, 64, K / 64, smem);
+  const int lane = TIDX() & 63, wid = TIDX() >> 6, wm = wid >> 2, wn = wid & 3, l15 = lane & 15, quad = lane >> 4;
+#pragma unroll
+  for (int i = 0; i < 8; ++i) {
+    const int t = tm * 256 + wm * 128 + i * 16 + l15, c0 = tn * 256 + wn * 64 + quad * 4; float s = 0.f;
 #pragma unroll
     for (int j = 0; j < 4; ++j) {
       const size_t off = (size_t)t * D_ + c0 + j * 16;
@@ -902,71 +928,79 @@
       if (gnext) { const f32x4 gv = *(const f32x4*)(gnext + c0 + j * 16); *(u32x2*)((bf16_t*)(p.ws + O_XG) + off) = (u32x2){pk2(xn[0] * gv[0], xn[1] * gv[1]), pk2(xn[2] * gv[2], xn[3] * gv[3])}; }
     }
     s += __shfl_xor(s, 16); s += __shfl_xor(s, 32);
-    if (quad == 0) ((float*)(p.ws + O_SSQ))[(size_t)t * 16 + tn * 2 + wn] = s;
-  }
-}
-constexpr int PF_ITEMS = 256 * 8;
+    if (quad == 0) ((float*)(p.ws + O_SSQ))[(size_t)t * 16 + tn * 4 + wn] = s;
+  }
+}
 DI void phase_f(const Params& p, int layer, unsigned char* smem) {
   const bf16_t* wl = (const bf16_t*)(p.ws + O_W) + (size_t)layer * W_LAYER;
-  xcd_tiles(32, 8, [&](int tm, int tn) { resid_tile(p, (const bf16_t*)(p.ws + O_MERGED), 1024, wl + W_OUT, layer == 0 ? p.x : p.out, p.ffn_norm + layer * D_, tm, tn, (bf16_t*)smem); });
+  xcd_tiles(16, 4, [&](int tm, int tn) { resid_tile(p, (const bf16_t*)(p.ws + O_MERGED), 1024, wl + W_OUT, layer == 0 ? p.x : p.out, p.ffn_norm + layer * D_, tm, tn, (bf16_t*)smem); });
 }
 DI void phase_h(const Params& p, int layer, unsigned char* smem) {
   const bf16_t* wl = (const bf16_t*)(p.ws + O_W) + (size_t)layer * W_LAYER;
-  xcd_tiles(32, 8, [&](int tm, int tn) { resid_tile(p, (const bf16_t*)(p.ws + O_ACT), DFF_, wl + W_DN, p.out, layer == 0 ? p.mix_norm + D_ : nullptr, tm, tn, (bf16_t*)smem); });
+  xcd_tiles(16, 4, [&](int tm, int tn) { resid_tile(p, (const bf16_t*)(p.ws + O_ACT), DFF_, wl + W_DN, p.out, layer == 0 ? p.mix_norm + D_ : nullptr, tm, tn, (bf16_t*)smem); });
 }
 
 struct UpRowPtr { const bf16_t* base; int s0;
   DI unsigned operator()(int r) const { const int s = s0 + r; return (unsigned)((s < 0 || s >= S_) ? 0 : s) * (unsigned)D_; }
   DI bool ok(int r) const { const int s = s0 + r; return s >= 0 && s < S_; } };
-constexpr int PG_MT = 33, PG_ITEMS = NB_ * PG_MT * 44;
+constexpr int PG_MT = 17;
 DI void ffnup_tile(const Params& p, int layer, int b, int mt, int tn, bf16_t* smem) {
   const bf16_t* wl = (const bf16_t*)(p.ws + O_W) + (size_t)layer * W_LAYER;
-  f32x4 acc[4][4]; zero_acc<4>(acc);
-  const int s0 = 126 * mt - 2;
-  UpRowPtr ap{(const bf16_t*)(p.ws + O_XG) + (size_t)b * S_ * D_, s0}; RowPtr bp{wl + W_UP + (size_t)tn * 128 * D_, (size_t)D_};
-  gemm_main<4, true>(acc, ap, 64, bp, 64, 16, smem);
-  const int tid = TIDX(), lane = tid & 63, wid = tid >> 6, wm = wid >> 1, wn = wid & 1, l15 = lane & 15, quad = lane >> 4;
-  constexpr int LDU = 68; float* U = (float*)smem; float* V = U + 128 * LDU;
-#pragma unroll
-  for (int i = 0; i < 4; ++i) {
-    const int row = wm * 64 + i * 16 + l15, s = s0 + row;
-    const float rs = (s >= 0 && s < S_) ? rstd_from16((const float*)(p.ws + O_SSQ) + ((size_t)b * S_ + s) * 16, 1.f / 1024.f) : 0.f;
-    float* dst = (wn ? V : U) + row * LDU + quad * 4;
-#pragma unroll
-    for (int j = 0; j < 4; ++j) *(f32x4*)(dst + j * 16) = acc[i][j] * rs;
-  }
-  __syncthreads();
-  const int c4 = (tid & 15) * 4, cg0 = tn * 64 + c4;
-  const float* cw = p.conv_w + (size_t)layer * 3 * DFF_ + cg0; const f32x4 w0 = *(const f32x4*)cw, w1 = *(const f32x4*)(cw + DFF_), w2 = *(const f32x4*)(cw + 2 * DFF_);
-  const f32x4 cb = *(const f32x4*)(p.conv_b + (size_t)layer * DFF_ + cg0);
-  bf16_t* act = (bf16_t*)(p.ws + O_ACT);
-#pragma unroll 2
-  for (int itr = 0; itr < 8; ++itr) {
-    const int i = (tid >> 4) + 16 * itr, s = s0 + i;
-    if (i >= 2 && s < S_) {
-      const f32x4 u0 = *(const f32x4*)(U + (i - 2) * LDU + c4), u1 = *(const f32x4*)(U + (i - 1) * LDU + c4), u2 = *(const f32x4*)(U + i * LDU + c4), vv = *(const f32x4*)(V + i * LDU + c4);
-      float o[4];
-#pragma unroll
-      for (int r = 0; r < 4; ++r) { const float uc = w0[r] * u0[r] + w1[r] * u1[r] + w2[r] * u2[r] + cb[r]; o[r] = uc * sigmoidf_(uc) * vv[r]; }
-      *(u32x2*)(act + ((size_t)b * S_ + s) * DFF_ + cg0) = (u32x2){pk2(o[0], o[1]), pk2(o[2], o[3])};
+  f32x4 acc[8][4]; zero_acc<8, 4>(acc);
+  const int s0 = 254 * mt - 2;
+  UpRowPtr ap{(const bf16_t*)(p.ws + O_XG) + (size_t)b * S_ * D_, s0}; RowPtr bp{wl + W_UP + (size_t)tn * 256 * D_, (size_t)D_};
+  gemm_main<8, 4, true>(acc, ap, 64, bp, 64, 16, smem);
+  const int tid = TIDX(), lane = tid & 63, wid = tid >> 6, wm = wid >> 2, wn = wid & 3, l15 = lane & 15, quad = lane >> 4;
+  constexpr int LDU = 132; float* U = (float*)smem;
+  if (wn < 2) {
+#pragma unroll
+    for (int i = 0; i < 8; ++i) {
+      const int row = wm * 128 + i * 16 + l15, s = s0 + row;
+      const float rs = (s >= 0 && s < S_) ? rstd_from16((const float*)(p.ws + O_SSQ) + ((size_t)b * S_ + s) * 16, 1.f / 1024.f) : 0.f;
+      float* dst = U + row * LDU + wn * 64 + quad * 4;
+#pragma unroll
+      for (int j = 0; j < 4; ++j) *(f32x4*)(dst + j * 16) = acc[i][j] * rs;
+    }
+  }
+  __syncthreads();
+  if (wn >= 2) {
+    const int cl = (wn - 2) * 64 + quad * 4;
+    bf16_t* act = (bf16_t*)(p.ws + O_ACT);
+#pragma unroll
+    for (int j = 0; j < 4; ++j) {
+      const int cg0 = tn * 128 + cl + j * 16;
+      const float* cw = p.conv_w + (size_t)layer * 3 * DFF_ + cg0; const f32x4 w0 = *(const f32x4*)cw, w1 = *(const f32x4*)(cw + DFF_), w2 = *(const f32x4*)(cw + 2 * DFF_);
+      const f32x4 cb = *(const f32x4*)(p.conv_b + (size_t)layer * DFF_ + cg0);
+#pragma unroll
+      for (int i = 0; i < 8; ++i) {
+        const int row = wm * 128 + i * 16 + l15, s = s0 + row;
+        if (row >= 2 && s < S_) {
+          const float rs = rstd_from16((const float*)(p.ws + O_SSQ) + ((size_t)b * S_ + s) * 16, 1.f / 1024.f);
+          const float* up = U + row * LDU + cl + j * 16;
+          const f32x4 u0 = *(const f32x4*)(up - 2 * LDU), u1 = *(const f32x4*)(up - LDU), u2 = *(const f32x4*)up;
+          float o[4];
+#pragma unroll
+          for (int r = 0; r < 4; ++r) { const float uc = w0[r] * u0[r] + w1[r] * u1[r] + w2[r] * u2[r] + cb[r]; o[r] = uc * sigmoidf_(uc) * (acc[i][j][r] * rs); }
+          *(u32x2*)(act + ((size_t)b * S_ + s) * DFF_ + cg0) = (u32x2){pk2(o[0], o[1]), pk2(o[2], o[3])};
+        }
+      }
     }
   }
   __syncthreads();
 }
 DI void phase_g(const Params& p, int layer, unsigned char* smem) {
-  xcd_tiles(PG_MT, 44, [&](int tmg, int tn) { ffnup_tile(p, layer, tmg / PG_MT, tmg % PG_MT, tn, (bf16_t*)smem); });
+  xcd_tiles(PG_MT, 22, [&](int tmg, int tn) { ffnup_tile(p, layer, tmg / PG_MT, tmg % PG_MT, tn, (bf16_t*)smem); });
 }
 
 DI void phase_final(const Params& p) {
   const int lane = TIDX() & 63, wid = TIDX() >> 6;
-  for (int it = blockIdx.x; it < T_ / 4; it += gridDim.x) {
-    const int t = it * 4 + wid; const float rs = rstd_from16((const float*)(p.ws + O_SSQ) + (size_t)t * 16, 1.f / 1024.f);
+  for (int it = blockIdx.x; it < T_ / 8; it += gridDim.x) {
+    const int t = it * 8 + wid; const float rs = rstd_from16((const float*)(p.ws + O_SSQ) + (size_t)t * 16, 1.f / 1024.f);
     float* xr = p.out + (size_t)t * D_;
 #pragma unroll
     for (int c = 0; c < 4; ++c) { const int k = c * 256 + lane * 4; const f32x4 v = *(const f32x4*)(xr + k), gv = *(const f32x4*)(p.final_norm + k); *(f32x4*)(xr + k) = v * rs * gv; }
   }
 }
-
 
 #define XB_TMO      128
 #define XB_XCNT(j)  (256  + 64 * (j))
@@ -1060,7 +1094,7 @@
     run_all<PH + 1>(p, smem, grid, xb);
   }
 }
-__global__ void __launch_bounds__(256, 2) mega_kernel(Params p) {
+__global__ void __launch_bounds__(NTHR, 2) mega_kernel(Params p) {
   __shared__ __attribute__((aligned(16))) unsigned char smem[SMEM_BYTES];
   __shared__ uint4 xb_words;
   if (threadIdx.x == 0) xb_words = make_uint4(0u, 0u, 0u, 0u);
@@ -1070,12 +1104,12 @@
   run_all<0>(p, smem, grid, xb);
 }
 #else
-template <int PH> __global__ void __launch_bounds__(256, 2) phase_kernel(Params p) {
+template <int PH> __global__ void __launch_bounds__(NTHR, 2) phase_kernel(Params p) {
   __shared__ __attribute__((aligned(16))) unsigned char smem[SMEM_BYTES];
   run_phase(p, PH, smem);
 }
 template <int PH> static void launch_phases(const Params& p, hipStream_t stream) {
-  hipLaunchKernelGGL((phase_kernel<PH>), dim3(1024), dim3(256), 0, stream, p);
+  hipLaunchKernelGGL((phase_kernel<PH>), dim3(256), dim3(NTHR), 0, stream, p);
   if constexpr (PH + 1 < N_PHASES) launch_phases<PH + 1>(p, stream);
 }
 #endif
@@ -1094,13 +1128,13 @@
   if (!grid_blocks) {
     int dev = 0, cus = 0, per_cu = 0;
     hipGetDevice(&dev); hipDeviceGetAttribute(&cus, hipDeviceAttributeMultiprocessorCount, dev);
-    hipOccupancyMaxActiveBlocksPerMultiprocessor(&per_cu, mega_kernel, 256, 0);
-    if (per_cu > 2) per_cu = 2;
+    hipOccupancyMaxActiveBlocksPerMultiprocessor(&per_cu, mega_kernel, NTHR, 0);
+    if (per_cu > 1) per_cu = 1;
     grid_blocks = cus * per_cu;
   }
   hipMemsetAsync(p.ws + O_BAR, 0, XCD_BAR_WORDS * 4, stream);
   void* args[] = {&p};
-  hipError_t e = hipLaunchCooperativeKernel((void*)mega_kernel, dim3(grid_blocks), dim3(256), args, 0, stream);
+  hipError_t e = hipLaunchCooperativeKernel((void*)mega_kernel, dim3(grid_blocks), dim3(NTHR), args, 0, stream);
   if (e != hipSuccess) fprintf(stderr, "cooperative launch failed: %s (grid %d)\n", hipGetErrorString(e), grid_blocks);
 #else
   launch_phases<0>(p, stream);
```

Result: faster. 7.131 ms (-2.1%).
